# Kernel tuning notes

Measured on AMD Instinct MI355X. Metric: run time of the kernel, lower is better.

The kernel has to match this reference:

```python
"""One layer of a chunk-causal hybrid streaming-encoder trunk (post-norm, DeepNorm).

Inputs: x (BATCH, SEQ, D_MODEL) float32 plus per-layer parameters stacked on a
leading DEPTH axis. Output: (BATCH, SEQ, D_MODEL).

Per layer:
  proj = h @ w_in  (one combined projection, columns partitioned among
         [SSD z | SSD x,B,C | SSD dt | FoX q | FoX k | FoX v | FoX forget logits |
          merge gate SSD | merge gate FoX])
  y_ssd = Mamba-2 SSD (causal depthwise conv on x/B/C, grouped B/C, chunked scan,
          D skip, SiLU(z) gate, grouped RMSNorm)
  y_att = forgetting attention (softmax logits + sum_{s<j<=t} log f_j, causal)
  mix   = (sigmoid(g_ssd) * y_ssd @ w_proj_ssd + sigmoid(g_att) * y_att @ w_proj_att) @ w_out
  h     = LayerNorm(alpha * h + mix)
  h     = LayerNorm(alpha * h + ConvFFN(h)),  ConvFFN = SwiGLU with causal width-3
          depthwise conv between up-projection and activation.
"""
import math
import jax, jax.numpy as jnp
from jax import lax
import numpy as np

D_MODEL = 4096
BATCH = 2
SEQ = 4096
DEPTH = 1

CHUNK = 64

SSD_EXPAND = 2
D_INNER = SSD_EXPAND * D_MODEL
SSD_HEAD_DIM = 64
SSD_HEADS = D_INNER // SSD_HEAD_DIM
SSD_STATE = 128
SSD_GROUPS = 8
SSD_HEADS_PER_GROUP = SSD_HEADS // SSD_GROUPS
SSD_CONV = 4
SSD_CONV_DIM = D_INNER + 2 * SSD_GROUPS * SSD_STATE

FOX_HEAD_DIM = 128
FOX_HEADS = D_MODEL // FOX_HEAD_DIM
D_ATT = FOX_HEADS * FOX_HEAD_DIM
Q_BLOCK = 128

D_FF = ((8 * D_MODEL // 3 + 255) // 256) * 256
FFN_CONV = 3

ALPHA = (2.0 * DEPTH) ** 0.25
BETA = (8.0 * DEPTH) ** -0.25
LN_EPS = 1e-5
RMS_EPS = 1e-5

IN_SIZES = (D_INNER, SSD_CONV_DIM, SSD_HEADS, D_ATT, D_ATT, D_ATT, FOX_HEADS, D_MODEL, D_MODEL)
D_IN_PROJ = sum(IN_SIZES)
IN_SPLITS = tuple(int(s) for s in np.cumsum(IN_SIZES)[:-1])


def _layer_norm(x, g, b):
    xf = x.astype(jnp.float32)
    mu = jnp.mean(xf, axis=-1, keepdims=True)
    xc = xf - mu
    var = jnp.mean(xc * xc, axis=-1, keepdims=True)
    out = xc * lax.rsqrt(var + LN_EPS) * g.astype(jnp.float32) + b.astype(jnp.float32)
    return out.astype(x.dtype)


def _causal_dwconv(x, w, b):
    k_width = w.shape[0]
    length = x.shape[1]
    xp = jnp.pad(x, ((0, 0), (k_width - 1, 0), (0, 0)))
    out = b
    for k in range(k_width):
        out = out + w[k] * xp[:, k:k + length]
    return out


def _ssd_branch(z, xbc, dt_raw, conv_w, conv_b, dt_bias, a_log, d_skip, norm_w):
    bsz, length, _ = z.shape
    nc = length // CHUNK
    G, R, P, N = SSD_GROUPS, SSD_HEADS_PER_GROUP, SSD_HEAD_DIM, SSD_STATE
    f32 = jnp.float32
    xbc = jax.nn.silu(_causal_dwconv(xbc, conv_w, conv_b))
    xs, bm, cm = jnp.split(xbc, [D_INNER, D_INNER + G * N], axis=-1)
    xs = xs.astype(f32).reshape(bsz, length, G, R, P)
    bm = bm.astype(f32).reshape(bsz, nc, CHUNK, G, N)
    cm = cm.astype(f32).reshape(bsz, nc, CHUNK, G, N)
    dt = jax.nn.softplus(dt_raw.astype(f32) + dt_bias.astype(f32)).reshape(bsz, length, G, R)
    a = -jnp.exp(a_log.astype(f32)).reshape(G, R)
    da = (dt * a).reshape(bsz, nc, CHUNK, G, R)
    xdt = (xs * dt[..., None]).reshape(bsz, nc, CHUNK, G, R, P)
    acs = jnp.cumsum(da, axis=2)
    seg = acs[:, :, :, None] - acs[:, :, None, :]
    tri = jnp.tril(jnp.ones((CHUNK, CHUNK), dtype=bool))[None, None, :, :, None, None]
    lmat = jnp.exp(jnp.where(tri, seg, -jnp.inf))
    cb = jnp.einsum("bclgn,bcsgn->bclsg", cm, bm)
    y_diag = jnp.einsum("bclsg,bclsgr,bcsgrp->bclgrp", cb, lmat, xdt)
    decay_to_end = jnp.exp(acs[:, :, -1:] - acs)
    states = jnp.einsum("bcsgn,bcsgr,bcsgrp->bcgrpn", bm, decay_to_end, xdt)
    chunk_decay = jnp.exp(acs[:, :, -1])

    def step(h, inp):
        s_c, d_c = inp
        return d_c[..., None, None] * h + s_c, h

    h0 = jnp.zeros((bsz, G, R, P, N), f32)
    _, prev = lax.scan(step, h0, (jnp.moveaxis(states, 1, 0), jnp.moveaxis(chunk_decay, 1, 0)))
    prev = jnp.moveaxis(prev, 0, 1)
    y_off = jnp.einsum("bclgn,bcgrpn,bclgr->bclgrp", cm, prev, jnp.exp(acs))
    y = (y_diag + y_off).reshape(bsz, length, G, R, P) + d_skip.astype(f32).reshape(G, R)[..., None] * xs
    y = y.reshape(bsz, length, D_INNER) * jax.nn.silu(z.astype(f32))
    yg = y.reshape(bsz, length, G, D_INNER // G)
    yg = yg * lax.rsqrt(jnp.mean(yg * yg, axis=-1, keepdims=True) + RMS_EPS)
    return (yg.reshape(bsz, length, D_INNER) * norm_w.astype(f32)).astype(z.dtype)


def _fox_branch(q, k, v, f_logit):
    bsz, length, _ = q.shape
    H, Dh = FOX_HEADS, FOX_HEAD_DIM
    scale = 1.0 / math.sqrt(Dh)
    q = q.reshape(bsz, length, H, Dh).transpose(0, 2, 1, 3)
    k = k.reshape(bsz, length, H, Dh).transpose(0, 2, 1, 3)
    v = v.reshape(bsz, length, H, Dh).transpose(0, 2, 1, 3)
    logf = jax.nn.log_sigmoid(f_logit.astype(jnp.float32))
    fcum = jnp.cumsum(logf, axis=1).transpose(0, 2, 1)
    outs = []
    for i in range(length // Q_BLOCK):
        lo, hi = i * Q_BLOCK, (i + 1) * Q_BLOCK
        s = jnp.einsum("bhqd,bhkd->bhqk", q[:, :, lo:hi], k[:, :, :hi],
                       preferred_element_type=jnp.float32) * scale
        s = s + fcum[:, :, lo:hi, None] - fcum[:, :, None, :hi]
        mask = (lo + jnp.arange(Q_BLOCK))[:, None] >= jnp.arange(hi)[None, :]
        p = jax.nn.softmax(jnp.where(mask, s, -jnp.inf), axis=-1)
        outs.append(jnp.einsum("bhqk,bhkd->bhqd", p.astype(v.dtype), v[:, :, :hi]))
    o = jnp.concatenate(outs, axis=2)
    return o.transpose(0, 2, 1, 3).reshape(bsz, length, D_ATT)


def setup_inputs(seed: int = 0) -> dict:
    key = jax.random.key(seed)
    ks = jax.random.split(key, 24)
    f32 = jnp.float32

    def nrm(k, shape, scale):
        return scale * jax.random.normal(k, shape, f32)

    dt0 = jnp.exp(jax.random.uniform(ks[4], (DEPTH, SSD_HEADS), f32,
                                     minval=math.log(1e-3), maxval=math.log(1e-1)))
    dt_bias = dt0 + jnp.log(-jnp.expm1(-dt0))
    a_log = jnp.log(jax.random.uniform(ks[5], (DEPTH, SSD_HEADS), f32, minval=1.0, maxval=16.0))
    return {
        "x": nrm(ks[0], (BATCH, SEQ, D_MODEL), 1.0),
        "w_in": nrm(ks[1], (DEPTH, D_MODEL, D_IN_PROJ), D_MODEL ** -0.5),
        "ssd_conv_w": nrm(ks[2], (DEPTH, SSD_CONV, SSD_CONV_DIM), SSD_CONV ** -0.5),
        "ssd_conv_b": nrm(ks[3], (DEPTH, SSD_CONV_DIM), 0.01),
        "ssd_dt_bias": dt_bias,
        "ssd_a_log": a_log,
        "ssd_d": 1.0 + nrm(ks[6], (DEPTH, SSD_HEADS), 0.01),
        "ssd_norm_w": 1.0 + nrm(ks[7], (DEPTH, D_INNER), 0.01),
        "fox_f_bias": 3.0 + nrm(ks[8], (DEPTH, FOX_HEADS), 0.5),
        "gate_bias": nrm(ks[9], (DEPTH, 2, D_MODEL), 0.01),
        "w_proj_ssd": nrm(ks[10], (DEPTH, D_INNER, D_MODEL), D_INNER ** -0.5),
        "w_proj_att": nrm(ks[11], (DEPTH, D_ATT, D_MODEL), D_ATT ** -0.5),
        "w_out": nrm(ks[12], (DEPTH, D_MODEL, D_MODEL), BETA * D_MODEL ** -0.5),
        "ln1_g": 1.0 + nrm(ks[13], (DEPTH, D_MODEL), 0.01),
        "ln1_b": nrm(ks[14], (DEPTH, D_MODEL), 0.01),
        "w_up": nrm(ks[15], (DEPTH, D_MODEL, 2 * D_FF), D_MODEL ** -0.5),
        "ffn_conv_w": nrm(ks[16], (DEPTH, FFN_CONV, 2 * D_FF), FFN_CONV ** -0.5),
        "ffn_conv_b": nrm(ks[17], (DEPTH, 2 * D_FF), 0.01),
        "w_down": nrm(ks[18], (DEPTH, D_FF, D_MODEL), BETA * D_FF ** -0.5),
        "ln2_g": 1.0 + nrm(ks[19], (DEPTH, D_MODEL), 0.01),
        "ln2_b": nrm(ks[20], (DEPTH, D_MODEL), 0.01),
    }


def reference(x, w_in, ssd_conv_w, ssd_conv_b, ssd_dt_bias, ssd_a_log, ssd_d, ssd_norm_w,
              fox_f_bias, gate_bias, w_proj_ssd, w_proj_att, w_out, ln1_g, ln1_b,
              w_up, ffn_conv_w, ffn_conv_b, w_down, ln2_g, ln2_b):
    h = x
    for layer in range(DEPTH):
        proj = jnp.einsum("bld,de->ble", h, w_in[layer])
        z, xbc, dt_raw, q, k, v, f_logit, g_ssd, g_att = jnp.split(proj, IN_SPLITS, axis=-1)
        y_ssd = _ssd_branch(z, xbc, dt_raw, ssd_conv_w[layer], ssd_conv_b[layer],
                            ssd_dt_bias[layer], ssd_a_log[layer], ssd_d[layer], ssd_norm_w[layer])
        y_att = _fox_branch(q, k, v, f_logit + fox_f_bias[layer])
        merged = (jax.nn.sigmoid(g_ssd + gate_bias[layer, 0]) * jnp.einsum("ble,ed->bld", y_ssd, w_proj_ssd[layer])
                  + jax.nn.sigmoid(g_att + gate_bias[layer, 1]) * jnp.einsum("ble,ed->bld", y_att, w_proj_att[layer]))
        mix = jnp.einsum("bld,de->ble", merged, w_out[layer])
        h = _layer_norm(ALPHA * h + mix, ln1_g[layer], ln1_b[layer])
        u = _causal_dwconv(jnp.einsum("bld,df->blf", h, w_up[layer]), ffn_conv_w[layer], ffn_conv_b[layer])
        val, gate = jnp.split(u, 2, axis=-1)
        f = jnp.einsum("blf,fd->bld", jax.nn.silu(gate) * val, w_down[layer])
        h = _layer_norm(ALPHA * h + f, ln2_g[layer], ln2_b[layer])
    return h
```

## Files before the change

### kernel.hip

```cpp
#include <hip/hip_runtime.h>
#include <cstdio>
#include <cstdint>

#ifndef PROBE_MASK
#define PROBE_MASK 0
#endif
#ifndef MK_ONE_LAUNCH
#define MK_ONE_LAUNCH 1
#endif

namespace cfg {
constexpr int D_MODEL = 4096, BATCH = 2, SEQ = 4096, T = BATCH * SEQ;
constexpr int D_INNER = 8192, SSD_P = 64, SSD_H = 128, SSD_N = 128, SSD_G = 8, SSD_R = 16, CONV_DIM = 10240;
constexpr int FOX_HD = 128, FOX_H = 32, D_ATT = 4096, D_FF = 11008;
constexpr int OFF_DT = 18432, OFF_Q = 18560, OFF_F = 30848, OFF_GS = 30880, NPROJ = 39072;
constexpr int PZ = 0, PXBC = 8192, PQ = 18432, PK = 22528, PV = 26624, PGS = 30720, PGA = 34816, LDP = 38912, PSMALL = 38912, NWIN = 39168;
constexpr int KM = 12288;
constexpr int NSLAB = 8, KSLAB = 512;
constexpr float ALPHA = 1.189207115002721f;
constexpr float LN_EPS = 1e-5f, RMS_EPS = 1e-5f;
constexpr size_t MiB = 1u << 20;
constexpr size_t WS_CTL = 0, CTL_ZERO_BYTES = 1 * MiB;
constexpr size_t WS_XB = 1 * MiB, WS_WIN = 65 * MiB, WS_WP = 371 * MiB, WS_WO = 467 * MiB, WS_WUP = 499 * MiB, WS_WD = 671 * MiB;
constexpr size_t WS_PROJ = 757 * MiB, WS_DTF = 1365 * MiB, WS_XACT = 1429 * MiB, WS_DTV = 1589 * MiB, WS_LC = 1593 * MiB, WS_CT = 1594 * MiB, WS_SSQ = 1595 * MiB;
constexpr size_t WS_AM = 1603 * MiB, WS_M1 = 1795 * MiB, WS_MG = 1923 * MiB, WS_H1 = 1987 * MiB, WS_H1B = 2115 * MiB, WS_END = 2179 * MiB;
constexpr size_t WS_U = WS_PROJ, WS_ACT = WS_PROJ + 344 * MiB;
static_assert(WS_WIN + (size_t)NWIN * D_MODEL * 2 == WS_WP && WS_WP + (size_t)D_MODEL * KM * 2 == WS_WO && WS_WUP + (size_t)2 * D_FF * D_MODEL * 2 == WS_WD && WS_WD + (size_t)D_MODEL * D_FF * 2 == WS_PROJ, "ws map (weights)");
static_assert(WS_PROJ + (size_t)T * LDP * 2 == WS_DTF && WS_DTF + (size_t)NSLAB * T * 256 * 4 == WS_XACT && WS_XACT + (size_t)T * CONV_DIM * 2 == WS_DTV && WS_AM + (size_t)T * KM * 2 == WS_M1, "ws map (activations)");
static_assert(WS_ACT + (size_t)T * D_FF * 2 <= WS_DTF && WS_U + (size_t)T * 2 * D_FF * 2 == WS_ACT, "u/act overlay proj");
constexpr int CW_BAR = 4096;
}
using namespace cfg;

#define LAS __attribute__((address_space(3)))
#define GAS __attribute__((address_space(1)))
typedef unsigned short bf16;
typedef short bf16x8 __attribute__((ext_vector_type(8)));
typedef float f32x4 __attribute__((ext_vector_type(4)));
typedef float f32x2 __attribute__((ext_vector_type(2)));
typedef unsigned u32x4 __attribute__((ext_vector_type(4)));
typedef unsigned u32x2 __attribute__((ext_vector_type(2)));
#define LDS_WAIT() asm volatile("s_waitcnt lgkmcnt(0)" ::: "memory")
#define VM_WAIT() asm volatile("s_waitcnt vmcnt(0)" ::: "memory")

__device__ __forceinline__ unsigned cvt_pk_bf16(float lo, float hi) { unsigned r; asm volatile("v_cvt_pk_bf16_f32 %0, %1, %2" : "=v"(r) : "v"(lo), "v"(hi)); return r; }
__device__ __forceinline__ float bf_lo(unsigned w) { return __uint_as_float(w << 16); }
__device__ __forceinline__ float bf_hi(unsigned w) { return __uint_as_float(w & 0xffff0000u); }
__device__ __forceinline__ float bf2f(bf16 b) { return __uint_as_float(((unsigned)b) << 16); }
__device__ __forceinline__ float silu_f(float x) { return x / (1.f + __expf(-x)); }
__device__ __forceinline__ float sigmoid_f(float x) { return 1.f / (1.f + __expf(-x)); }
__device__ __forceinline__ float softplus_f(float x) { return x > 20.f ? x : log1pf(__expf(x)); }
__device__ __forceinline__ float logsigmoid_f(float x) { return fminf(x, 0.f) - log1pf(__expf(-fabsf(x))); }

namespace pg8 {
constexpr int BM = 256, BK = 64, HALF = 128, HTB = HALF * BK * 2, STAGE_BYTES = 8 * HTB, NXCD = 8, WGM = 8;
__host__ __device__ __forceinline__ int lds_byte(int r, int c) { const int st = (r >> 4) * 2 + (c >> 5), rr = r & 15, cc = c & 31, ob = rr * 64 + cc * 2; return st * 1024 + (ob ^ (((ob >> 9) & 1) << 5)); }
__host__ __device__ __forceinline__ void stage_rc(int b, int& R, int& C) { const int st = b / 1024, sb = b % 1024, swz = sb ^ (((sb >> 9) & 1) << 5); R = (st >> 1) * 16 + swz / 64; C = (st & 1) * 32 + (swz % 64) / 2; }
__host__ __device__ __forceinline__ int perm32(int rho) { const int n = rho >> 4, i = rho & 15; return 8 * (i >> 2) + 4 * n + (i & 3); }

struct Unit { int pm, pn, ka; };
struct Gemm { const bf16* A; const bf16* Bt; int lda, ldb, K; };

struct StaticOrder {
    int nM, nN, nwg, G, c;
    __host__ __device__ void init(int M, int N, int G_, int c_) { nM = M / BM; nN = N / BM; nwg = nM * nN; G = G_; c = c_; }
    __host__ __device__ bool next(int i, Unit& u) const {
        const long L = (long)i * G + c; if (L >= nwg) return false;
        int wgid = (int)L; { const int q = nwg / NXCD, r = nwg % NXCD, xcd = wgid % NXCD, off = wgid / NXCD; wgid = (xcd < r ? xcd * (q + 1) : r * (q + 1) + (xcd - r) * q) + off; }
        const int nig = WGM * nN, gid = wgid / nig, fm = gid * WGM, gsz = (nM - fm) < WGM ? (nM - fm) : WGM;
        u.pm = fm + ((wgid % nig) % gsz); u.pn = (wgid % nig) / gsz; u.ka = 0; return true;
    }
    __device__ __forceinline__ void a_ready(const Unit&) const {}
    __device__ __forceinline__ void done(const Unit&) const {}
};
struct SplitKOrder {
    int nM, nS, kslab, G, c;
    __host__ __device__ bool next(int i, Unit& u) const { const long L = (long)i * G + c; if (L >= (long)nM * nS) return false; u.pm = (int)(L % nM); u.pn = 0; u.ka = (int)(L / nM) * kslab; return true; }
    __device__ __forceinline__ void a_ready(const Unit&) const {}
    __device__ __forceinline__ void done(const Unit&) const {}
};

struct EpiStoreBf16 {
    static constexpr bool PERM = true;
    bf16* O; int ldc;
    __device__ __forceinline__ void operator()(const f32x4 (&acc)[2][2][4][2], const Unit& u, int wr, int wc, int fr, int fq) const {
        const int row0 = u.pm * BM + wr * 64 + fr, col0 = u.pn * BM + wc * 32 + 8 * fq;
#pragma unroll
        for (int ai = 0; ai < 2; ++ai)
#pragma unroll
            for (int m = 0; m < 4; ++m) { bf16* rowp = O + (size_t)(row0 + ai * HALF + m * 16) * ldc + col0;
#pragma unroll
                for (int bj = 0; bj < 2; ++bj) { const f32x4 v0 = acc[ai][bj][m][0], v1 = acc[ai][bj][m][1];
                    u32x4 w; w.x = cvt_pk_bf16(v0[0], v0[1]); w.y = cvt_pk_bf16(v0[2], v0[3]); w.z = cvt_pk_bf16(v1[0], v1[1]); w.w = cvt_pk_bf16(v1[2], v1[3]);
                    *(u32x4*)(rowp + bj * HALF) = w; } }
    }
};
struct EpiSlabF32 {
    static constexpr bool PERM = false;
    float* C; int kslab; size_t slab_stride;
    __device__ __forceinline__ void operator()(const f32x4 (&acc)[2][2][4][2], const Unit& u, int wr, int wc, int fr, int fq) const {
        float* base = C + (size_t)(u.ka / kslab) * slab_stride;
        const int row0 = u.pm * BM + wr * 64 + fr, col0 = wc * 32 + 4 * fq;
#pragma unroll
        for (int ai = 0; ai < 2; ++ai)
#pragma unroll
            for (int m = 0; m < 4; ++m) { float* rowp = base + (size_t)(row0 + ai * HALF + m * 16) * 256 + col0;
#pragma unroll
                for (int bj = 0; bj < 2; ++bj)
#pragma unroll
                    for (int n = 0; n < 2; ++n) *(f32x4*)(rowp + bj * HALF + n * 16) = acc[ai][bj][m][n]; }
    }
};
struct EpiGate1 {
    static constexpr bool PERM = false;
    const bf16* proj; const float* gb; float* M1;
    __device__ __forceinline__ void operator()(const f32x4 (&acc)[2][2][4][2], const Unit& u, int wr, int wc, int fr, int fq) const {
        const int row0 = u.pm * BM + wr * 64 + fr, col0 = u.pn * BM + wc * 32 + 4 * fq;
        f32x4 bv[2][2];
#pragma unroll
        for (int bj = 0; bj < 2; ++bj)
#pragma unroll
            for (int n = 0; n < 2; ++n) bv[bj][n] = *(const f32x4*)(gb + col0 + bj * HALF + n * 16);
#pragma unroll
        for (int ai = 0; ai < 2; ++ai)
#pragma unroll
            for (int m = 0; m < 4; ++m) { const size_t r = (size_t)(row0 + ai * HALF + m * 16);
#pragma unroll
                for (int bj = 0; bj < 2; ++bj)
#pragma unroll
                    for (int n = 0; n < 2; ++n) { const int c = col0 + bj * HALF + n * 16; const u32x2 g = *(const u32x2*)(proj + r * LDP + PGS + c);
                        f32x4 o; o[0] = sigmoid_f(bf_lo(g.x) + bv[bj][n][0]) * acc[ai][bj][m][n][0]; o[1] = sigmoid_f(bf_hi(g.x) + bv[bj][n][1]) * acc[ai][bj][m][n][1];
                        o[2] = sigmoid_f(bf_lo(g.y) + bv[bj][n][2]) * acc[ai][bj][m][n][2]; o[3] = sigmoid_f(bf_hi(g.y) + bv[bj][n][3]) * acc[ai][bj][m][n][3];
                        *(f32x4*)(M1 + r * D_MODEL + c) = o; } }
    }
};
struct EpiGate2 {
    static constexpr bool PERM = true;
    const bf16* proj; const float* gb; const float* M1; bf16* MG;
    __device__ __forceinline__ void operator()(const f32x4 (&acc)[2][2][4][2], const Unit& u, int wr, int wc, int fr, int fq) const {
        const int row0 = u.pm * BM + wr * 64 + fr, col0 = u.pn * BM + wc * 32 + 8 * fq;
#pragma unroll
        for (int ai = 0; ai < 2; ++ai)
#pragma unroll
            for (int m = 0; m < 4; ++m) { const size_t r = (size_t)(row0 + ai * HALF + m * 16);
#pragma unroll
                for (int bj = 0; bj < 2; ++bj) { const int c = col0 + bj * HALF;
                    const u32x4 g = *(const u32x4*)(proj + r * LDP + PGA + c); const f32x4 b0 = *(const f32x4*)(gb + c), b1 = *(const f32x4*)(gb + c + 4);
                    const f32x4 p0 = *(const f32x4*)(M1 + r * D_MODEL + c), p1 = *(const f32x4*)(M1 + r * D_MODEL + c + 4);
                    const f32x4 v0 = acc[ai][bj][m][0], v1 = acc[ai][bj][m][1];
                    const float o0 = p0[0] + sigmoid_f(bf_lo(g.x) + b0[0]) * v0[0], o1 = p0[1] + sigmoid_f(bf_hi(g.x) + b0[1]) * v0[1];
                    const float o2 = p0[2] + sigmoid_f(bf_lo(g.y) + b0[2]) * v0[2], o3 = p0[3] + sigmoid_f(bf_hi(g.y) + b0[3]) * v0[3];
                    const float o4 = p1[0] + sigmoid_f(bf_lo(g.z) + b1[0]) * v1[0], o5 = p1[1] + sigmoid_f(bf_hi(g.z) + b1[1]) * v1[1];
                    const float o6 = p1[2] + sigmoid_f(bf_lo(g.w) + b1[2]) * v1[2], o7 = p1[3] + sigmoid_f(bf_hi(g.w) + b1[3]) * v1[3];
                    u32x4 w; w.x = cvt_pk_bf16(o0, o1); w.y = cvt_pk_bf16(o2, o3); w.z = cvt_pk_bf16(o4, o5); w.w = cvt_pk_bf16(o6, o7);
                    *(u32x4*)(MG + r * D_MODEL + c) = w; } }
    }
};
struct EpiResid {
    static constexpr bool PERM = false;
    const float* base; float* out;
    __device__ __forceinline__ void operator()(const f32x4 (&acc)[2][2][4][2], const Unit& u, int wr, int wc, int fr, int fq) const {
        const int row0 = u.pm * BM + wr * 64 + fr, col0 = u.pn * BM + wc * 32 + 4 * fq;
#pragma unroll
        for (int ai = 0; ai < 2; ++ai)
#pragma unroll
            for (int m = 0; m < 4; ++m) { const size_t off = (size_t)(row0 + ai * HALF + m * 16) * D_MODEL + col0;
#pragma unroll
                for (int bj = 0; bj < 2; ++bj)
#pragma unroll
                    for (int n = 0; n < 2; ++n) { const f32x4 bs = *(const f32x4*)(base + off + bj * HALF + n * 16); *(f32x4*)(out + off + bj * HALF + n * 16) = bs * ALPHA + acc[ai][bj][m][n]; } }
    }
};

template <class Epi, class Sched, bool ALIGN_EPI>
__device__ __forceinline__ void gemm_phase(LAS unsigned char* lds, const Gemm g, const Sched& S, const Epi& E) {
    const int tid = threadIdx.x, wid = __builtin_amdgcn_readfirstlane(tid >> 6), lane = tid & 63, wr = wid >> 2, wc = wid & 3, fr = lane & 15, fq = lane >> 4;
    const int nt = g.K / BK;
    unsigned voffA[2], voffB[2];
#pragma unroll
    for (int i = 0; i < 2; ++i) { int R, C; stage_rc(tid * 16 + i * 8192, R, C); const int Rb = Epi::PERM ? ((R & ~31) + perm32(R & 31)) : R;
        voffA[i] = (unsigned)(R * g.lda + C) * 2u; voffB[i] = (unsigned)(Rb * g.ldb + C) * 2u; }
    const size_t kstep = (size_t)(BK * 2);
    const size_t hA = (size_t)HALF * g.lda * 2, hB = (size_t)HALF * g.ldb * 2;
    const unsigned ldsw = (unsigned)wid * 1024u;
    const int aoff = lds_byte(wr * 64 + fr, fq * 8), boff = lds_byte(wc * 32 + fr, fq * 8);
#define PG8_SA(b, h) (((b) * 2 + (h)) * HTB)
#define PG8_SB(b, h) ((4 + (b) * 2 + (h)) * HTB)
#define PG8_STAGE(bufoff, gbase, voff) do { _Pragma("unroll") for (int _i = 0; _i < 2; ++_i) \
        __builtin_amdgcn_global_load_lds((const unsigned*)((const char*)(gbase) + (voff)[_i]), (LAS unsigned*)(lds + (bufoff) + ldsw + _i * 8192), 16, 0, 0); } while (0)
#define PG8_LDA(dst, b, h) do { _Pragma("unroll") for (int m = 0; m < 4; ++m) _Pragma("unroll") for (int k = 0; k < 2; ++k) dst[m][k] = *(const LAS bf16x8*)(lds + PG8_SA(b, h) + aoff + m * 2048 + k * 1024); } while (0)
#define PG8_LDB(dst, b, h) do { _Pragma("unroll") for (int n = 0; n < 2; ++n) _Pragma("unroll") for (int k = 0; k < 2; ++k) dst[n][k] = *(const LAS bf16x8*)(lds + PG8_SB(b, h) + boff + n * 2048 + k * 1024); } while (0)
#define PG8_MMA(ai, bj, At, Bt) do { __builtin_amdgcn_s_setprio(1); _Pragma("unroll") for (int m = 0; m < 4; ++m) _Pragma("unroll") for (int n = 0; n < 2; ++n) _Pragma("unroll") for (int k = 0; k < 2; ++k) \
        acc[ai][bj][m][n] = __builtin_amdgcn_mfma_f32_16x16x32_bf16(Bt[n][k], At[m][k], acc[ai][bj][m][n], 0, 0, 0); __builtin_amdgcn_s_setprio(0); } while (0)
#define PG8_WAIT_V(n) asm volatile("s_waitcnt vmcnt(" #n ")" ::: "memory")
#define PG8_WAIT_L(n) asm volatile("s_waitcnt lgkmcnt(" #n ")" ::: "memory")
#define PG8_BAR __builtin_amdgcn_s_barrier()
#define PG8_SCHED __builtin_amdgcn_sched_barrier(0)
    Unit cur, nxt; int ui = 0;
    if (!S.next(0, cur)) return;
    f32x4 acc[2][2][4][2];
#pragma unroll
    for (int a = 0; a < 2; ++a)
#pragma unroll
        for (int b = 0; b < 2; ++b)
#pragma unroll
            for (int m = 0; m < 4; ++m)
#pragma unroll
                for (int n = 0; n < 2; ++n) acc[a][b][m][n] = (f32x4){0.f, 0.f, 0.f, 0.f};
    bf16x8 At[4][2], B0[2][2], B1[2][2];
    const char* cA = (const char*)g.A + (size_t)cur.pm * 2 * hA + (size_t)cur.ka * 2; const char* cB = (const char*)g.Bt + (size_t)cur.pn * 2 * hB + (size_t)cur.ka * 2;
    S.a_ready(cur);
    PG8_STAGE(PG8_SB(0, 0), cB, voffB); PG8_STAGE(PG8_SB(0, 1), cB + hB, voffB); PG8_STAGE(PG8_SA(0, 0), cA, voffA); PG8_STAGE(PG8_SA(0, 1), cA + hA, voffA);
    if (wr == 1) PG8_BAR;
    PG8_WAIT_V(2); PG8_BAR;
    PG8_STAGE(PG8_SB(1, 0), cB + kstep, voffB); PG8_STAGE(PG8_SA(1, 0), cA + kstep, voffA); PG8_STAGE(PG8_SB(1, 1), cB + hB + kstep, voffB);
    PG8_WAIT_V(6); PG8_BAR;
    for (;;) {
        const bool has_next = S.next(ui + 1, nxt);
        const char* nA = has_next ? (const char*)g.A + (size_t)nxt.pm * 2 * hA + (size_t)nxt.ka * 2 : cA; const char* nB = has_next ? (const char*)g.Bt + (size_t)nxt.pn * 2 * hB + (size_t)nxt.ka * 2 : cB;
        for (int t = 0; t < nt; t += 2) {
            const bool last = (t == nt - 2);
            const char* a1 = cA + (size_t)(t + 1) * kstep;
            const char* a2 = last ? nA : cA + (size_t)(t + 2) * kstep; const char* b2 = last ? nB : cB + (size_t)(t + 2) * kstep;
            const char* a3 = a2 + kstep; const char* b3 = b2 + kstep;
            if (last && has_next) S.a_ready(nxt);
            PG8_LDB(B0, 0, 0); PG8_LDB(B1, 0, 1); PG8_SCHED; PG8_LDA(At, 0, 0); PG8_STAGE(PG8_SA(1, 1), a1 + hA, voffA);
            PG8_WAIT_V(8); PG8_WAIT_L(0); PG8_BAR; PG8_MMA(0, 0, At, B0); PG8_MMA(0, 1, At, B1); PG8_BAR; PG8_SCHED;
            PG8_LDA(At, 0, 1); PG8_STAGE(PG8_SB(0, 0), b2, voffB); PG8_STAGE(PG8_SB(0, 1), b2 + hB, voffB); PG8_STAGE(PG8_SA(0, 0), a2, voffA);
            PG8_WAIT_V(8); PG8_WAIT_L(0); PG8_BAR; PG8_MMA(1, 0, At, B0); PG8_MMA(1, 1, At, B1); PG8_BAR; PG8_SCHED;
            PG8_LDB(B0, 1, 0); PG8_LDB(B1, 1, 1); PG8_SCHED; PG8_LDA(At, 1, 0); PG8_STAGE(PG8_SA(0, 1), a2 + hA, voffA);
            PG8_WAIT_V(8); PG8_WAIT_L(0); PG8_BAR; PG8_MMA(0, 0, At, B0); PG8_MMA(0, 1, At, B1); PG8_BAR; PG8_SCHED;
            PG8_LDA(At, 1, 1); PG8_STAGE(PG8_SB(1, 0), b3, voffB); PG8_STAGE(PG8_SB(1, 1), b3 + hB, voffB); PG8_STAGE(PG8_SA(1, 0), a3, voffA);
            PG8_WAIT_V(8); PG8_WAIT_L(0); PG8_BAR; PG8_MMA(1, 0, At, B0); PG8_MMA(1, 1, At, B1); PG8_BAR; PG8_SCHED;
        }
        if constexpr (ALIGN_EPI) { if (wr == 0) PG8_BAR; }
        E(acc, cur, wr, wc, fr, fq); S.done(cur);
        if (!has_next) break;
#pragma unroll
        for (int a = 0; a < 2; ++a)
#pragma unroll
            for (int b = 0; b < 2; ++b)
#pragma unroll
                for (int m = 0; m < 4; ++m)
#pragma unroll
                    for (int n = 0; n < 2; ++n) acc[a][b][m][n] = (f32x4){0.f, 0.f, 0.f, 0.f};
        cur = nxt; cA = nA; cB = nB; ++ui;
        if constexpr (ALIGN_EPI) { if (wr == 1) PG8_BAR; }
    }
    PG8_WAIT_V(0);
    if constexpr (!ALIGN_EPI) { if (wr == 0) PG8_BAR; }
    PG8_BAR;
#undef PG8_SA
#undef PG8_SB
#undef PG8_STAGE
#undef PG8_LDA
#undef PG8_LDB
#undef PG8_MMA
#undef PG8_WAIT_V
#undef PG8_WAIT_L
#undef PG8_BAR
#undef PG8_SCHED
}
}

#define XB_TMO      128
#define XB_XCNT(j)  (256  + 64 * (j))
#define XB_XSUB(j)  (1280 + 64 * (j))
#define XB_XGEN(j)  (2304 + 64 * (j))
#define XB_TOP      3328
#define XB_TOPGEN   3392
#define XCD_BAR_WORDS 3456
#define XB_SPIN_CAP (1u << 20)
__device__ __forceinline__ unsigned xb_ld(unsigned* p)              { return __hip_atomic_load(p, __ATOMIC_RELAXED, __HIP_MEMORY_SCOPE_AGENT); }
__device__ __forceinline__ unsigned xb_add(unsigned* p, unsigned v) { return __hip_atomic_fetch_add(p, v, __ATOMIC_RELAXED, __HIP_MEMORY_SCOPE_AGENT); }
__device__ __forceinline__ unsigned xb_xcc_id() { return (unsigned)__builtin_amdgcn_s_getreg((3 << 11) | 20) & 0xFu; }
#define XB_SPIN(cond, bar) do { unsigned _sp = 0; while (cond) { __builtin_amdgcn_s_sleep(1); \
    if ((++_sp & 255u) == 0u) { if (xb_ld(&(bar)[XB_TMO])) break; if (_sp > XB_SPIN_CAP) { atomicAdd(&(bar)[XB_TMO], 1u); break; } } } } while (0)
struct XcdBarrier { unsigned* bar; unsigned x; volatile LAS unsigned* st; };
__device__ __forceinline__ XcdBarrier xcd_barrier_post(unsigned* bar, volatile LAS unsigned* st) {
    XcdBarrier b; b.bar = bar; b.x = xb_xcc_id(); b.st = st;
    if (threadIdx.x == 0) (void)xb_add(&bar[XB_XCNT(b.x)], 1u);
    return b;
}
__device__ __forceinline__ void xcd_barrier_complete(unsigned* bar, unsigned x, unsigned& nloc, unsigned& nx) {
    const unsigned G = gridDim.x * gridDim.y * gridDim.z;
    unsigned sum, cnt, mine, sp = 0u;
    for (;;) {
        sum = 0u; cnt = 0u; mine = 0u;
#pragma unroll
        for (unsigned j = 0; j < 16; ++j) { const unsigned c = xb_ld(&bar[XB_XCNT(j)]); sum += c; cnt += (c > 0u) ? 1u : 0u; mine = (j == x) ? c : mine; }
        if (sum == G) break;
        __builtin_amdgcn_s_sleep(1);
        if ((++sp & 255u) == 0u) { if (xb_ld(&bar[XB_TMO])) break; if (sp > XB_SPIN_CAP) { atomicAdd(&bar[XB_TMO], 1u); break; } }
    }
    nloc = mine > 0u ? mine : 1u; nx = cnt > 0u ? cnt : 1u;
}
__device__ __forceinline__ void xcd_barrier(const XcdBarrier& b) {
    asm volatile("s_waitcnt vmcnt(0)" ::: "memory");
    __syncthreads();
    if (threadIdx.x == 0) {
        unsigned* bar = b.bar;
        __builtin_amdgcn_s_waitcnt(0);
        unsigned nloc = b.st[0], nx = b.st[1];
        if (nloc == 0u) { xcd_barrier_complete(bar, b.x, nloc, nx); b.st[0] = nloc; b.st[1] = nx; }
        const unsigned old = xb_add(&bar[XB_XSUB(b.x)], 1u);
        const unsigned gen = old / nloc;
        if (old + 1u == (gen + 1u) * nloc) {
            __builtin_amdgcn_fence(__ATOMIC_RELEASE, "agent");
            asm volatile("s_waitcnt vmcnt(0)" ::: "memory");
            const unsigned og = xb_add(&bar[XB_TOP], 1u);
            const unsigned tg = og / nx;
            if (og + 1u == (tg + 1u) * nx) xb_add(&bar[XB_TOPGEN], 1u);
            else XB_SPIN(xb_ld(&bar[XB_TOPGEN]) == tg, bar);
            __builtin_amdgcn_fence(__ATOMIC_ACQUIRE, "agent");
            xb_add(&bar[XB_XGEN(b.x)], 1u);
            asm volatile("s_waitcnt vmcnt(0)" ::: "memory");
        } else {
            XB_SPIN(xb_ld(&bar[XB_XGEN(b.x)]) == gen, bar);
            __builtin_amdgcn_fence(__ATOMIC_ACQUIRE, "agent");
            asm volatile("s_waitcnt vmcnt(0)" ::: "memory");
        }
    }
    __syncthreads();
}

constexpr int NWAVES = 8;
constexpr int RING_BYTES = 131072, MISC_OFF = RING_BYTES + 320, LDS_BYTES = 147456;
struct Params {
    const float* in[21]; float* out; unsigned char* ws; int ph_lo, ph_hi;
};
struct Frame {
    LAS unsigned char* lds; int tid, lane, wave, G, gw, ngw;
    const float *x, *w_in, *conv_w, *conv_b, *dt_bias, *a_log, *ssd_d, *norm_w, *f_bias, *gate_bias, *w_pssd, *w_patt, *w_out, *ln1_g, *ln1_b, *w_up, *fconv_w, *fconv_b, *w_down, *ln2_g, *ln2_b;
    float* out;
    bf16 *XB, *WIN, *WP, *WO, *WUP, *WD, *PROJ, *XACT, *AM, *MG, *H1B, *U, *ACT;
    float *DTF, *DTV, *LC, *CT, *SSQ, *M1, *H1;
};

__device__ __forceinline__ void transpose_item(const float* __restrict__ W, int N, int k0, int n0, bf16* dst, int ldt, const float* kscale, LAS float* scr, int lane) {
    float v[32];
#pragma unroll
    for (int i = 0; i < 32; ++i) { const int kk = 2 * i + (lane >> 5); v[i] = __builtin_nontemporal_load(W + (size_t)(k0 + kk) * N + n0 + (lane & 31)); }
    if (kscale) {
#pragma unroll
        for (int i = 0; i < 32; ++i) { const int kk = 2 * i + (lane >> 5); v[i] *= kscale[k0 + kk]; } }
#pragma unroll
    for (int i = 0; i < 32; ++i) { const int kk = 2 * i + (lane >> 5); scr[kk * 33 + (lane & 31)] = v[i]; }
    LDS_WAIT();
    const int c = lane & 7;
#pragma unroll
    for (int j = 0; j < 4; ++j) { const int n = (lane >> 3) + 8 * j; const LAS float* s = scr + (8 * c) * 33 + n;
        u32x4 o; o.x = cvt_pk_bf16(s[0 * 33], s[1 * 33]); o.y = cvt_pk_bf16(s[2 * 33], s[3 * 33]); o.z = cvt_pk_bf16(s[4 * 33], s[5 * 33]); o.w = cvt_pk_bf16(s[6 * 33], s[7 * 33]);
        *(u32x4*)(dst + (size_t)n * ldt + 8 * c) = o; }
    LDS_WAIT();
}
__device__ __forceinline__ int win_row(int n) {
    return n < OFF_DT ? n : (n < OFF_Q ? PSMALL + (n - OFF_DT) : (n < OFF_F ? n - 128 : (n < OFF_GS ? PSMALL + 128 + (n - OFF_F) : n - 160)));
}
__device__ __forceinline__ void p0_prologue(Frame& F) {
    LAS float* scr = (LAS float*)(F.lds + F.wave * 16384);
    constexpr int I_IN = (D_MODEL / 64) * (NPROJ / 32), I_PS = (D_INNER / 64) * (D_MODEL / 32), I_PA = (D_ATT / 64) * (D_MODEL / 32), I_O = (D_MODEL / 64) * (D_MODEL / 32);
    constexpr int I_UP = (D_MODEL / 64) * (2 * D_FF / 32), I_DN = (D_FF / 64) * (D_MODEL / 32);
    constexpr int NITEMS = I_IN + I_PS + I_PA + I_O + I_UP + I_DN;
    for (int it = F.gw; it < NITEMS; it += F.ngw) {
        int r = it;
        if (r < I_IN) { const int nb = NPROJ / 32, kb = r / nb, n0 = (r % nb) * 32; transpose_item(F.w_in, NPROJ, kb * 64, n0, F.WIN + (size_t)win_row(n0) * D_MODEL + kb * 64, D_MODEL, nullptr, scr, F.lane); continue; } r -= I_IN;
        if (r < I_PS) { const int nb = D_MODEL / 32, kb = r / nb, n0 = (r % nb) * 32; transpose_item(F.w_pssd, D_MODEL, kb * 64, n0, F.WP + (size_t)n0 * KM + kb * 64, KM, F.norm_w, scr, F.lane); continue; } r -= I_PS;
        if (r < I_PA) { const int nb = D_MODEL / 32, kb = r / nb, n0 = (r % nb) * 32; transpose_item(F.w_patt, D_MODEL, kb * 64, n0, F.WP + (size_t)n0 * KM + D_INNER + kb * 64, KM, nullptr, scr, F.lane); continue; } r -= I_PA;
        if (r < I_O) { const int nb = D_MODEL / 32, kb = r / nb, n0 = (r % nb) * 32; transpose_item(F.w_out, D_MODEL, kb * 64, n0, F.WO + (size_t)n0 * D_MODEL + kb * 64, D_MODEL, nullptr, scr, F.lane); continue; } r -= I_O;
        if (r < I_UP) { const int nb = 2 * D_FF / 32, kb = r / nb, n0 = (r % nb) * 32; transpose_item(F.w_up, 2 * D_FF, kb * 64, n0, F.WUP + (size_t)n0 * D_MODEL + kb * 64, D_MODEL, nullptr, scr, F.lane); continue; } r -= I_UP;
        { const int nb = D_MODEL / 32, kb = r / nb, n0 = (r % nb) * 32; transpose_item(F.w_down, D_MODEL, kb * 64, n0, F.WD + (size_t)n0 * D_FF + kb * 64, D_FF, nullptr, scr, F.lane); }
    }
    const size_t gt = (size_t)F.gw * 64 + F.lane, nth = (size_t)F.ngw * 64;
    for (size_t i = gt; i < (size_t)T * D_MODEL / 8; i += nth) { const f32x4 a = *(const f32x4*)(F.x + i * 8), b = *(const f32x4*)(F.x + i * 8 + 4);
        u32x4 w; w.x = cvt_pk_bf16(a[0], a[1]); w.y = cvt_pk_bf16(a[2], a[3]); w.z = cvt_pk_bf16(b[0], b[1]); w.w = cvt_pk_bf16(b[2], b[3]); *(u32x4*)(F.XB + i * 8) = w; }
}

__device__ __forceinline__ void unpack8(const u32x4 w, float (&v)[8]) { v[0] = bf_lo(w.x); v[1] = bf_hi(w.x); v[2] = bf_lo(w.y); v[3] = bf_hi(w.y); v[4] = bf_lo(w.z); v[5] = bf_hi(w.z); v[6] = bf_lo(w.w); v[7] = bf_hi(w.w); }
__device__ __forceinline__ void p2_conv_item(Frame& F, int item) {
    const int tb = item / 20, cb = item % 20, t0 = tb * 16, c0 = cb * 512 + F.lane * 8;
    const bool first = (t0 & (SEQ - 1)) == 0;
    const bf16* src = F.PROJ + (size_t)t0 * LDP + PXBC + c0;
    u32x4 rw[19];
#pragma unroll
    for (int i = 0; i < 3; ++i) rw[i] = first ? (u32x4){0u, 0u, 0u, 0u} : *(const u32x4*)(src - (3 - i) * (size_t)LDP);
#pragma unroll
    for (int i = 0; i < 16; ++i) rw[3 + i] = *(const u32x4*)(src + (size_t)i * LDP);
    float w[4][8], bs[8];
#pragma unroll
    for (int k = 0; k < 4; ++k) { const f32x4 a = *(const f32x4*)(F.conv_w + k * CONV_DIM + c0), b = *(const f32x4*)(F.conv_w + k * CONV_DIM + c0 + 4);
#pragma unroll
        for (int j = 0; j < 4; ++j) { w[k][j] = a[j]; w[k][4 + j] = b[j]; } }
    { const f32x4 a = *(const f32x4*)(F.conv_b + c0), b = *(const f32x4*)(F.conv_b + c0 + 4);
#pragma unroll
      for (int j = 0; j < 4; ++j) { bs[j] = a[j]; bs[4 + j] = b[j]; } }
    float x0[8], x1[8], x2[8], x3[8];
    unpack8(rw[0], x0); unpack8(rw[1], x1); unpack8(rw[2], x2);
#pragma unroll
    for (int i = 0; i < 16; ++i) {
        unpack8(rw[3 + i], x3);
        float o[8];
#pragma unroll
        for (int j = 0; j < 8; ++j) { float a = bs[j]; a = fmaf(w[0][j], x0[j], a); a = fmaf(w[1][j], x1[j], a); a = fmaf(w[2][j], x2[j], a); a = fmaf(w[3][j], x3[j], a); o[j] = silu_f(a); x0[j] = x1[j]; x1[j] = x2[j]; x2[j] = x3[j]; }
        u32x4 q; q.x = cvt_pk_bf16(o[0], o[1]); q.y = cvt_pk_bf16(o[2], o[3]); q.z = cvt_pk_bf16(o[4], o[5]); q.w = cvt_pk_bf16(o[6], o[7]);
        *(u32x4*)(F.XACT + (size_t)(t0 + i) * CONV_DIM + c0) = q;
    }
}
__device__ __forceinline__ void p2_dt_item(Frame& F, int item) {
#pragma unroll
    for (int j = 0; j < 8; ++j) { const int e = item * 512 + j * 64 + F.lane, t = e >> 7, h = e & 127; float s = 0.f;
#pragma unroll
        for (int ks = 0; ks < NSLAB; ++ks) s += F.DTF[((size_t)ks * T + t) * 256 + h];
        F.DTV[(size_t)t * SSD_H + h] = softplus_f(s + F.dt_bias[h]); }
}
__device__ __forceinline__ void p2_fcum_item(Frame& F, int item) {
    const int b = item >> 6, c = item & 63, t = b * SEQ + c * 64 + F.lane;
#pragma unroll 1
    for (int h4 = 0; h4 < FOX_H; h4 += 4) {
        f32x4 s = (f32x4){0.f, 0.f, 0.f, 0.f};
#pragma unroll
        for (int ks = 0; ks < NSLAB; ++ks) s += *(const f32x4*)(F.DTF + ((size_t)ks * T + t) * 256 + 128 + h4);
#pragma unroll
        for (int j = 0; j < 4; ++j) { float v = logsigmoid_f(s[j] + F.f_bias[h4 + j]);
#pragma unroll
            for (int o = 1; o < 64; o <<= 1) { const float u = __shfl_up(v, o); if (F.lane >= o) v += u; }
            F.LC[(size_t)(b * FOX_H + h4 + j) * SEQ + c * 64 + F.lane] = v;
            if (F.lane == 63) F.CT[(b * FOX_H + h4 + j) * 64 + c] = v; }
    }
}
__device__ __forceinline__ void p2_prep(Frame& F) {
    constexpr int N_FC = BATCH * 64, N_CONV = (T / 16) * 20, N_DT = T * SSD_H / 512;
    for (int it = F.gw; it < N_FC + N_CONV + N_DT; it += F.ngw) {
        if (it < N_FC) p2_fcum_item(F, it); else if (it < N_FC + N_CONV) p2_conv_item(F, it - N_FC); else p2_dt_item(F, it - N_FC - N_CONV);
    }
}

__device__ __forceinline__ void p5_norm(Frame& F) {
    for (int t = F.gw; t < T; t += F.ngw) {
        const f32x4 q = *(const f32x4*)(F.SSQ + (size_t)t * 256 + F.lane * 4);
        float s0 = (q[0] + q[1]) + (q[2] + q[3]);
#pragma unroll
        for (int o = 1; o < 8; o <<= 1) s0 += __shfl_xor(s0, o);
        const float r0 = rsqrtf(s0 * (1.f / 1024.f) + RMS_EPS);
        bf16* row = F.AM + (size_t)t * KM + F.lane * 8;
        u32x4 rw[16];
#pragma unroll
        for (int j = 0; j < 16; ++j) rw[j] = *(const u32x4*)(row + j * 512);
#pragma unroll
        for (int j = 0; j < 16; ++j) { const int g = j >> 1; const float r = __shfl(r0, g * 8);
            u32x4 w = rw[j]; float v[8]; unpack8(w, v);
            w.x = cvt_pk_bf16(v[0] * r, v[1] * r); w.y = cvt_pk_bf16(v[2] * r, v[3] * r); w.z = cvt_pk_bf16(v[4] * r, v[5] * r); w.w = cvt_pk_bf16(v[6] * r, v[7] * r);
            *(u32x4*)(row + j * 512) = w; }
    }
}

__device__ __forceinline__ float wave_sum(float v) {
#pragma unroll
    for (int o = 1; o < 64; o <<= 1) v += __shfl_xor(v, o);
    return v;
}
template <bool WITH_BF16> __device__ __forceinline__ void ln_rows(Frame& F, const float* src, const float* g, const float* b, float* dst, bf16* dstb) {
    f32x4 nx[16];
    if (F.gw < T) { const f32x4* xr = (const f32x4*)(src + (size_t)F.gw * D_MODEL) + F.lane;
#pragma unroll
        for (int j = 0; j < 16; ++j) nx[j] = xr[64 * j]; }
    for (int t = F.gw; t < T; t += F.ngw) {
        f32x4 v[16]; float s = 0.f;
#pragma unroll
        for (int j = 0; j < 16; ++j) { v[j] = nx[j]; s += (v[j][0] + v[j][1]) + (v[j][2] + v[j][3]); }
        if (t + F.ngw < T) { const f32x4* xr = (const f32x4*)(src + (size_t)(t + F.ngw) * D_MODEL) + F.lane;
#pragma unroll
            for (int j = 0; j < 16; ++j) nx[j] = xr[64 * j]; }
        const float mean = wave_sum(s) * (1.f / D_MODEL); float q = 0.f;
#pragma unroll
        for (int j = 0; j < 16; ++j) { v[j] = v[j] - mean; q += (v[j][0] * v[j][0] + v[j][1] * v[j][1]) + (v[j][2] * v[j][2] + v[j][3] * v[j][3]); }
        const float rstd = rsqrtf(wave_sum(q) * (1.f / D_MODEL) + LN_EPS);
#pragma unroll
        for (int j = 0; j < 16; ++j) { const int c = (64 * j + F.lane) * 4; const f32x4 gg = *(const f32x4*)(g + c), bb = *(const f32x4*)(b + c); const f32x4 o = v[j] * rstd * gg + bb;
            *(f32x4*)(dst + (size_t)t * D_MODEL + c) = o;
            if (WITH_BF16) { u32x2 w; w.x = cvt_pk_bf16(o[0], o[1]); w.y = cvt_pk_bf16(o[2], o[3]); *(u32x2*)(dstb + (size_t)t * D_MODEL + c) = w; } }
    }
}

__device__ __forceinline__ void p11_act_item(Frame& F, int item) {
    const int tb = item / 43, cb = item % 43, t0 = tb * 16, c0 = cb * 256 + F.lane * 4;
    const bool first = (t0 & (SEQ - 1)) == 0;
    const bf16* src = F.U + (size_t)t0 * (2 * D_FF) + c0;
    u32x2 rv[18], rg[18];
#pragma unroll
    for (int i = 0; i < 2; ++i) { rv[i] = first ? (u32x2){0u, 0u} : *(const u32x2*)(src - (2 - i) * (size_t)(2 * D_FF)); rg[i] = first ? (u32x2){0u, 0u} : *(const u32x2*)(src - (2 - i) * (size_t)(2 * D_FF) + D_FF); }
#pragma unroll
    for (int i = 0; i < 16; ++i) { rv[2 + i] = *(const u32x2*)(src + (size_t)i * (2 * D_FF)); rg[2 + i] = *(const u32x2*)(src + (size_t)i * (2 * D_FF) + D_FF); }
    f32x4 wv[3], wg[3];
#pragma unroll
    for (int k = 0; k < 3; ++k) { wv[k] = *(const f32x4*)(F.fconv_w + k * 2 * D_FF + c0); wg[k] = *(const f32x4*)(F.fconv_w + k * 2 * D_FF + D_FF + c0); }
    const f32x4 bv = *(const f32x4*)(F.fconv_b + c0), bg = *(const f32x4*)(F.fconv_b + D_FF + c0);
    auto up4 = [](const u32x2 w) { return (f32x4){bf_lo(w.x), bf_hi(w.x), bf_lo(w.y), bf_hi(w.y)}; };
    f32x4 v0 = up4(rv[0]), v1 = up4(rv[1]), g0 = up4(rg[0]), g1 = up4(rg[1]);
#pragma unroll
    for (int i = 0; i < 16; ++i) {
        const f32x4 v2 = up4(rv[2 + i]), g2 = up4(rg[2 + i]);
        const f32x4 cv = bv + wv[0] * v0 + wv[1] * v1 + wv[2] * v2, cg = bg + wg[0] * g0 + wg[1] * g1 + wg[2] * g2;
        u32x2 w; w.x = cvt_pk_bf16(silu_f(cg[0]) * cv[0], silu_f(cg[1]) * cv[1]); w.y = cvt_pk_bf16(silu_f(cg[2]) * cv[2], silu_f(cg[3]) * cv[3]);
        *(u32x2*)(F.ACT + (size_t)(t0 + i) * D_FF + c0) = w;
        v0 = v1; v1 = v2; g0 = g1; g1 = g2;
    }
}

namespace ssd {
typedef float f32x16 __attribute__((ext_vector_type(16)));
typedef LAS char* lptr;
constexpr int PCM = 272, PBM = 272, PBT = 144, PXT = 144, PHB = 272;
constexpr int O_CM = 0, O_BM = O_CM + 64 * PCM, O_BT = O_BM + 64 * PBM, O_XT = O_BT + 128 * PBT, O_HB = O_XT + 64 * PXT, O_VEC = O_HB + 64 * PHB, SSD_LDS = O_VEC + 1024;
constexpr int V_DT = 0, V_ACS = 256, V_W = 512, V_E = 768;
__device__ __forceinline__ int crow(int r, int hi) { return (r & 3) + 8 * (r >> 2) + 4 * hi; }
__device__ __forceinline__ void tr_block_write(const u32x4 (&blk)[8], lptr base, int pitch, int cg, int tg) {
#pragma unroll
    for (int j = 0; j < 8; ++j) {
        u32x4 o;
#pragma unroll
        for (int m = 0; m < 4; ++m) { const unsigned a = blk[2 * m][j >> 1], b = blk[2 * m + 1][j >> 1];
            o[m] = (j & 1) ? ((a >> 16) | (b & 0xffff0000u)) : ((a & 0xffffu) | (b << 16)); }
        *(LAS u32x4*)(base + (cg * 8 + j) * pitch + tg * 16) = o;
    }
}
struct Pre { u32x4 nat[4]; u32x4 blk[8]; float dtr; };
__device__ __forceinline__ void loads(Pre& P, const bf16* XACT, const float* DTV, size_t t0, int h, int g, int tid, int wid, int lane) {
    const int rowA = tid >> 4, ch = tid & 15;
    const bf16* cm = XACT + (t0 + rowA) * CONV_DIM + D_INNER + SSD_G * SSD_N + g * SSD_N + ch * 8;
    const bf16* bm = XACT + (t0 + rowA) * CONV_DIM + D_INNER + g * SSD_N + ch * 8;
    P.nat[0] = *(const u32x4*)cm; P.nat[1] = *(const u32x4*)(cm + 32 * (size_t)CONV_DIM); P.nat[2] = *(const u32x4*)bm; P.nat[3] = *(const u32x4*)(bm + 32 * (size_t)CONV_DIM);
    if (wid == 4) { const int cg = lane >> 3, tg = lane & 7; const bf16* p = XACT + (t0 + tg * 8) * CONV_DIM + h * SSD_P + cg * 8;
#pragma unroll
        for (int i = 0; i < 8; ++i) P.blk[i] = *(const u32x4*)(p + (size_t)i * CONV_DIM); }
    else if (wid == 5 || wid == 6) { const int idx = (wid - 5) * 64 + lane, cg = idx >> 3, tg = idx & 7; const bf16* p = XACT + (t0 + tg * 8) * CONV_DIM + D_INNER + g * SSD_N + cg * 8;
#pragma unroll
        for (int i = 0; i < 8; ++i) P.blk[i] = *(const u32x4*)(p + (size_t)i * CONV_DIM); }
    else if (wid == 7) P.dtr = DTV[(t0 + lane) * SSD_H + h];
}
__device__ __forceinline__ bf16x8 pack8f(const float (&v)[8]) { u32x4 w = {cvt_pk_bf16(v[0], v[1]), cvt_pk_bf16(v[2], v[3]), cvt_pk_bf16(v[4], v[5]), cvt_pk_bf16(v[6], v[7])}; return *reinterpret_cast<bf16x8*>(&w); }
__device__ __forceinline__ void phase(lptr lds, const bf16* PROJ, const bf16* XACT, const float* DTV, const float* a_log, const float* dskip, bf16* AM, float* SSQ, int G, int bx) {
    const int tid = threadIdx.x, wid = __builtin_amdgcn_readfirstlane(tid >> 6), lane = tid & 63, r32 = lane & 31, hi = lane >> 5;
    const LAS float* vec = (const LAS float*)(lds + O_VEC);
    for (int bh = bx; bh < BATCH * SSD_H; bh += G) {
        const int b = bh / SSD_H, h = bh % SSD_H, g = h / SSD_R;
        const float a = -__expf(a_log[h]), dsk = dskip[h];
        const size_t row0 = (size_t)b * SEQ;
        f32x16 st = {};
        Pre P;
        loads(P, XACT, DTV, row0, h, g, tid, wid, lane);
        for (int c = 0; c < SEQ / 64; ++c) {
            const size_t t0 = row0 + (size_t)c * 64;
            { const int rowA = tid >> 4, ch = tid & 15;
              *(LAS u32x4*)(lds + O_CM + rowA * PCM + ch * 16) = P.nat[0]; *(LAS u32x4*)(lds + O_CM + (rowA + 32) * PCM + ch * 16) = P.nat[1];
              *(LAS u32x4*)(lds + O_BM + rowA * PBM + ch * 16) = P.nat[2]; *(LAS u32x4*)(lds + O_BM + (rowA + 32) * PBM + ch * 16) = P.nat[3]; }
            if (wid == 4) tr_block_write(P.blk, lds + O_XT, PXT, lane >> 3, lane & 7);
            else if (wid == 5 || wid == 6) { const int idx = (wid - 5) * 64 + lane; tr_block_write(P.blk, lds + O_BT, PBT, idx >> 3, idx & 7); }
            else if (wid == 7) { const float dtv = P.dtr; float acs = dtv * a;
#pragma unroll
                for (int o = 1; o < 64; o <<= 1) { const float u = __shfl_up(acs, o); if (lane >= o) acs += u; }
                const float a63 = __shfl(acs, 63);
                LAS float* vw = (LAS float*)(lds + O_VEC);
                vw[V_DT / 4 + lane] = dtv; vw[V_ACS / 4 + lane] = acs; vw[V_W / 4 + lane] = __expf(a63 - acs) * dtv; vw[V_E / 4 + lane] = __expf(acs); }
            { const int nt = wid & 3, pt = wid >> 2; lptr hb = lds + O_HB + (32 * pt + r32) * PHB + (32 * nt + 4 * hi) * 2;
#pragma unroll
              for (int q = 0; q < 4; ++q) { u32x2 w; w.x = cvt_pk_bf16(st[4 * q], st[4 * q + 1]); w.y = cvt_pk_bf16(st[4 * q + 2], st[4 * q + 3]); *(LAS u32x2*)(hb + 16 * q) = w; } }
            LDS_WAIT(); __syncthreads();
            if (c + 1 < SEQ / 64) loads(P, XACT, DTV, t0 + 64, h, g, tid, wid, lane);
            if (wid < 4) {
                const int lt = wid & 1, pt2 = wid >> 1;
                const bf16* zp = PROJ + (t0 + 32 * lt + r32) * LDP + PZ + h * SSD_P + 32 * pt2 + 4 * hi;
                u32x2 zr[4];
#pragma unroll
                for (int q = 0; q < 4; ++q) zr[q] = *(const u32x2*)(zp + 8 * q);
                const float acsl = vec[V_ACS / 4 + 32 * lt + r32];
                bf16x8 gf[2][2];
                const lptr cmrow = lds + O_CM + (32 * lt + r32) * PCM + hi * 16;
#pragma unroll
                for (int s_ = 0; s_ < 2; ++s_) if (s_ <= lt) {
                    f32x16 cb = {};
                    const lptr bmrow = lds + O_BM + (32 * s_ + r32) * PBM + hi * 16;
#pragma unroll
                    for (int kk = 0; kk < 8; ++kk) cb = __builtin_amdgcn_mfma_f32_32x32x16_bf16(*(const LAS bf16x8*)(bmrow + kk * 32), *(const LAS bf16x8*)(cmrow + kk * 32), cb, 0, 0, 0);
                    float gv[16];
#pragma unroll
                    for (int q = 0; q < 4; ++q) { const f32x4 as4 = *(const LAS f32x4*)(vec + V_ACS / 4 + 32 * s_ + 8 * q + 4 * hi), dt4 = *(const LAS f32x4*)(vec + V_DT / 4 + 32 * s_ + 8 * q + 4 * hi);
#pragma unroll
                        for (int e = 0; e < 4; ++e) { const int srow = 32 * s_ + 8 * q + 4 * hi + e; gv[4 * q + e] = (srow <= 32 * lt + r32) ? cb[4 * q + e] * __expf(acsl - as4[e]) * dt4[e] : 0.f; } }
                    { float t8[8];
#pragma unroll
                      for (int e = 0; e < 8; ++e) t8[e] = gv[e];
                      gf[s_][0] = pack8f(t8);
#pragma unroll
                      for (int e = 0; e < 8; ++e) t8[e] = gv[8 + e];
                      gf[s_][1] = pack8f(t8); }
                }
                f32x16 y = {};
                { const lptr hbrow = lds + O_HB + (32 * pt2 + r32) * PHB + hi * 16;
#pragma unroll
                  for (int kk = 0; kk < 8; ++kk) y = __builtin_amdgcn_mfma_f32_32x32x16_bf16(*(const LAS bf16x8*)(hbrow + kk * 32), *(const LAS bf16x8*)(cmrow + kk * 32), y, 0, 0, 0); }
                { const float el = vec[V_E / 4 + 32 * lt + r32];
#pragma unroll
                  for (int r = 0; r < 16; ++r) y[r] *= el; }
                const lptr xtrow = lds + O_XT + (32 * pt2 + r32) * PXT + hi * 8;
#pragma unroll
                for (int s_ = 0; s_ < 2; ++s_) if (s_ <= lt) {
#pragma unroll
                    for (int s2 = 0; s2 < 2; ++s2) { const u32x2 lo = *(const LAS u32x2*)(xtrow + (32 * s_ + 16 * s2) * 2), hi2 = *(const LAS u32x2*)(xtrow + (32 * s_ + 16 * s2 + 8) * 2);
                        u32x4 aw = {lo.x, lo.y, hi2.x, hi2.y};
                        y = __builtin_amdgcn_mfma_f32_32x32x16_bf16(*reinterpret_cast<bf16x8*>(&aw), gf[s_][s2], y, 0, 0, 0); }
                }
                float ss = 0.f;
                bf16* op = AM + (t0 + 32 * lt + r32) * KM + h * SSD_P + 32 * pt2 + 4 * hi;
#pragma unroll
                for (int q = 0; q < 4; ++q) { float o4[4];
#pragma unroll
                    for (int e = 0; e < 4; ++e) { const int p = 32 * pt2 + 8 * q + 4 * hi + e; const float xs = bf2f(*(const LAS bf16*)(lds + O_XT + p * PXT + (32 * lt + r32) * 2));
                        const float zv = (e & 1) ? bf_hi(e < 2 ? zr[q].x : zr[q].y) : bf_lo(e < 2 ? zr[q].x : zr[q].y);
                        const float ov = (y[4 * q + e] + dsk * xs) * silu_f(zv); o4[e] = ov; ss += ov * ov; }
                    u32x2 w; w.x = cvt_pk_bf16(o4[0], o4[1]); w.y = cvt_pk_bf16(o4[2], o4[3]); *(u32x2*)(op + 8 * q) = w; }
                ss += __shfl_xor(ss, 32);
                if (hi == 0) SSQ[(t0 + 32 * lt + r32) * 256 + h * 2 + pt2] = ss;
            }
            { const int nt = wid & 3, pt = wid >> 2; const float cdec = vec[V_E / 4 + 63];
#pragma unroll
              for (int r = 0; r < 16; ++r) st[r] *= cdec;
              const lptr btrow = lds + O_BT + (32 * nt + r32) * PBT + hi * 16; const lptr xtrow = lds + O_XT + (32 * pt + r32) * PXT + hi * 16;
#pragma unroll
              for (int ks = 0; ks < 4; ++ks) { const u32x4 xr = *(const LAS u32x4*)(xtrow + ks * 32);
                  const f32x4 w0 = *(const LAS f32x4*)(vec + V_W / 4 + 16 * ks + 8 * hi), w1 = *(const LAS f32x4*)(vec + V_W / 4 + 16 * ks + 8 * hi + 4);
                  float xv[8]; unpack8(xr, xv);
#pragma unroll
                  for (int e = 0; e < 4; ++e) { xv[e] *= w0[e]; xv[4 + e] *= w1[e]; }
                  st = __builtin_amdgcn_mfma_f32_32x32x16_bf16(*(const LAS bf16x8*)(btrow + ks * 32), pack8f(xv), st, 0, 0, 0); } }
            LDS_WAIT(); __syncthreads();
        }
    }
}
}

namespace fox {
constexpr float SCALE = 0.08838834764831845f;
constexpr int NW = 8, QBLK = 32, KVBLK = 64, QB = NW * QBLK, D = 128;
constexpr int SHM_V = KVBLK * D * 2, SHM_K = KVBLK * D * 2;
constexpr int OFF_WS = 2 * SHM_V + 2 * SHM_K, OFF_BL = OFF_WS + NW * 64 * 4, OFF_PREF = OFF_BL + SEQ * 4, ATTN_LDS = OFF_PREF + 256;
constexpr float THR = 8.f;
typedef short s16x4 __attribute__((ext_vector_type(4)));
typedef float f32x16 __attribute__((ext_vector_type(16)));
typedef LAS char* lptr;
#define KSWZ(row, colB) ((row) * 256 + ((colB) ^ (((row) & 7) << 4)))
#define SBAR() __builtin_amdgcn_sched_barrier(0)
__device__ __forceinline__ int v_st(int k, int c) { const int kk = (k & ~0xC) | ((k & 4) << 1) | ((k & 8) >> 1); return ((kk >> 3) * 4 + (c >> 5)) * 512 + ((kk & 7) * 32 + (c & 31)) * 2; }
__device__ __forceinline__ int v_rd_base(int lane) { return ((lane & 3) << 3) | (((lane >> 2) & 3) << 6) | (((lane >> 4) & 1) << 5) | (((lane >> 5) & 1) << 8); }
constexpr int v_rd_off(int d0, int ks, int half) { return d0 * 512 + ks * 4096 + half * 2048; }
__device__ __forceinline__ int crow(int r, int hi) { return (r & 3) + 8 * (r >> 2) + 4 * hi; }
__device__ __forceinline__ bf16x8 ld8(const bf16* p) { return *reinterpret_cast<const bf16x8*>(p); }
__device__ __forceinline__ void mask_tile(f32x16& p0, f32x16& p1, int dq) {
    const float NEG = -__builtin_inff();
#pragma unroll
    for (int r = 0; r < 16; ++r) { const int c = (r & 3) + 8 * (r >> 2); if (dq - c < 0) p0[r] = NEG; if (dq - c - 32 < 0) p1[r] = NEG; }
}
__device__ __forceinline__ void partialSM(f32x16& p0, f32x16& p1, float& m_reg, float& mn, float& alpha) {
    float pmax = p0[0];
#pragma unroll
    for (int r = 1; r < 16; ++r) pmax = fmaxf(pmax, p0[r]);
#pragma unroll
    for (int r = 0; r < 16; ++r) pmax = fmaxf(pmax, p1[r]);
    { auto rr = __builtin_amdgcn_permlane32_swap(__float_as_uint(pmax), __float_as_uint(pmax), false, false); pmax = fmaxf(__uint_as_float(rr[0]), __uint_as_float(rr[1])); }
    constexpr float C2 = 1.4426950408889634f * SCALE;
    if (__builtin_expect(__all((pmax - m_reg) * SCALE <= THR), 1)) { mn = m_reg; alpha = 1.f; }
    else { mn = fmaxf(m_reg, pmax); alpha = __builtin_amdgcn_exp2f((m_reg - mn) * C2); m_reg = mn; }
    const float mnL = -mn * C2;
#pragma unroll
    for (int r = 0; r < 16; ++r) p0[r] = fmaf(p0[r], C2, mnL);
#pragma unroll
    for (int r = 0; r < 16; ++r) p1[r] = fmaf(p1[r], C2, mnL);
#pragma unroll
    for (int r = 0; r < 16; ++r) p0[r] = __builtin_amdgcn_exp2f(p0[r]);
}
__device__ __forceinline__ void finishSM(f32x16& p0, f32x16& p1, float alpha, float& l_reg, bf16x8& pa0, bf16x8& pa1, bf16x8& pa2, bf16x8& pa3) {
#pragma unroll
    for (int r = 0; r < 16; ++r) p1[r] = __builtin_amdgcn_exp2f(p1[r]);
    float ps = 0;
#pragma unroll
    for (int r = 0; r < 16; ++r) ps += p0[r];
#pragma unroll
    for (int r = 0; r < 16; ++r) ps += p1[r];
    { auto rr = __builtin_amdgcn_permlane32_swap(__float_as_uint(ps), __float_as_uint(ps), false, false); ps = __uint_as_float(rr[0]) + __uint_as_float(rr[1]); }
    l_reg = l_reg * alpha + ps;
#define PK4(P, B_, OUT) do { unsigned a0 = cvt_pk_bf16(P[B_+0], P[B_+1]), a1 = cvt_pk_bf16(P[B_+2], P[B_+3]);                          \
        unsigned b0 = cvt_pk_bf16(P[B_+4], P[B_+5]), b1 = cvt_pk_bf16(P[B_+6], P[B_+7]);                                             \
        auto r0 = __builtin_amdgcn_permlane32_swap(a0, b0, false, false); auto r1 = __builtin_amdgcn_permlane32_swap(a1, b1, false, false); \
        u32x4 w = {r0[0], r1[0], r0[1], r1[1]}; OUT = *reinterpret_cast<bf16x8*>(&w); } while (0)
    PK4(p0, 0, pa0); PK4(p0, 8, pa1); PK4(p1, 0, pa2); PK4(p1, 8, pa3);
#undef PK4
}
template <int KB>
__device__ __forceinline__ void qkt(f32x16& p0, f32x16& p1, lptr K_lds, int r32, int hi, const bf16x8* qr, const LAS float* blk) {
    { const LAS f32x4* bp = (const LAS f32x4*)blk;
      const f32x4 a0 = bp[0], a1 = bp[2], a2 = bp[4], a3 = bp[6], c0 = bp[8], c1 = bp[10], c2 = bp[12], c3 = bp[14];
      p0 = (f32x16){a0[0], a0[1], a0[2], a0[3], a1[0], a1[1], a1[2], a1[3], a2[0], a2[1], a2[2], a2[3], a3[0], a3[1], a3[2], a3[3]};
      p1 = (f32x16){c0[0], c0[1], c0[2], c0[3], c1[0], c1[1], c1[2], c1[3], c2[0], c2[1], c2[2], c2[3], c3[0], c3[1], c3[2], c3[3]}; }
    lptr kb[4];
#pragma unroll
    for (int dd = 0; dd < 4; ++dd) kb[dd] = K_lds + KB * SHM_K + KSWZ(r32, (dd * 16 + hi * 8) * 2);
#pragma unroll
    for (int d0 = 0; d0 < 8; ++d0) { lptr a = kb[d0 & 3] + (d0 >> 2) * 128;
        bf16x8 b0 = *(const LAS bf16x8*)(a);
        bf16x8 b1 = *(const LAS bf16x8*)(a + 32 * 256);
        p0 = __builtin_amdgcn_mfma_f32_32x32x16_bf16(b0, qr[d0], p0, 0, 0, 0);
        p1 = __builtin_amdgcn_mfma_f32_32x32x16_bf16(b1, qr[d0], p1, 0, 0, 0); }
}
template <int VB>
__device__ __forceinline__ void pv_tile(f32x16* o, int vb0, bf16x8 pa0, bf16x8 pa1, bf16x8 pa2, bf16x8 pa3) {
#define TRRD(dst, off) asm volatile("ds_read_b64_tr_b16 %0, %1 offset:%2" : "=&v"(dst) : "v"(vb0), "i"(off) : "memory")
#define PV_D0(d0) do { s16x4 l0, l1, l2, l3, h0, h1, h2, h3; constexpr int b_ = VB * SHM_V + v_rd_off(d0, 0, 0); \
        TRRD(l0, b_); TRRD(h0, b_ + 2048); TRRD(l1, b_ + 4096); TRRD(h1, b_ + 6144); TRRD(l2, b_ + 8192); TRRD(h2, b_ + 10240); TRRD(l3, b_ + 12288); TRRD(h3, b_ + 14336); \
        asm volatile("s_waitcnt lgkmcnt(0)" ::: "memory"); SBAR();   \
        o[d0] = __builtin_amdgcn_mfma_f32_32x32x16_bf16(pa0, (bf16x8){l0[0], l0[1], l0[2], l0[3], h0[0], h0[1], h0[2], h0[3]}, o[d0], 0, 0, 0);   \
        o[d0] = __builtin_amdgcn_mfma_f32_32x32x16_bf16(pa1, (bf16x8){l1[0], l1[1], l1[2], l1[3], h1[0], h1[1], h1[2], h1[3]}, o[d0], 0, 0, 0);   \
        o[d0] = __builtin_amdgcn_mfma_f32_32x32x16_bf16(pa2, (bf16x8){l2[0], l2[1], l2[2], l2[3], h2[0], h2[1], h2[2], h2[3]}, o[d0], 0, 0, 0);   \
        o[d0] = __builtin_amdgcn_mfma_f32_32x32x16_bf16(pa3, (bf16x8){l3[0], l3[1], l3[2], l3[3], h3[0], h3[1], h3[2], h3[3]}, o[d0], 0, 0, 0); } while (0)
    PV_D0(0); PV_D0(1); PV_D0(2); PV_D0(3);
#undef PV_D0
#undef TRRD
}
struct BlockRef { const bf16* Q; const bf16* K; const bf16* V; bf16* O; int P0; };
struct Seam { bf16x8 qr[8]; bf16x8 st_v0, st_v1, st_k0, st_k1; };
#define ROWB(p, k0, half) ((const char*)((p) + (size_t)(k0) * LDP) + ((half) ? voff1 : voff0))
#define VMW() asm volatile("s_waitcnt vmcnt(0)" ::: "memory")
#define VMWN(n) asm volatile("s_waitcnt vmcnt(%0)" :: "i"(n) : "memory")
#define SLOAD_H(Kp, Vp, k0) do { S.st_v0 = ld8((const bf16*)ROWB(Vp, k0, 0)); S.st_v1 = ld8((const bf16*)ROWB(Vp, k0, 1)); S.st_k0 = ld8((const bf16*)ROWB(Kp, k0, 0)); S.st_k1 = ld8((const bf16*)ROWB(Kp, k0, 1)); } while (0)
#define SWRITE_HK(bf) do { *(LAS bf16x8*)(K_lds + (bf) * SHM_K + kws) = S.st_k0; *(LAS bf16x8*)(K_lds + (bf) * SHM_K + kws + 32 * 256) = S.st_k1; } while (0)
#define SWRITE_HV(bf) do { *(LAS bf16x8*)(V_lds + (bf) * SHM_V + vst0) = S.st_v0; *(LAS bf16x8*)(V_lds + (bf) * SHM_V + vst1) = S.st_v1; } while (0)
#define SWRITE_H(bf) do { SWRITE_HV(bf); SWRITE_HK(bf); } while (0)
__device__ __forceinline__ void prime(const BlockRef& cur, lptr lds, Seam& S) {
    const int tid = threadIdx.x, wid = __builtin_amdgcn_readfirstlane(tid >> 6), lane = tid & 63, r32 = lane & 31, hi = lane >> 5;
    const int sr = tid >> 4, sc = (tid & 15) * 8, kws = KSWZ(sr, sc * 2); lptr K_lds = lds + 2 * SHM_V;
    const unsigned voff0 = (unsigned)(sr * LDP + sc) * 2u, voff1 = voff0 + 32u * LDP * 2u;
#pragma unroll
    for (int d0 = 0; d0 < 8; ++d0) S.qr[d0] = ld8((const bf16*)((const char*)cur.Q + (unsigned)((wid * QBLK + r32) * LDP + hi * 8) * 2u + d0 * 32));
    SLOAD_H(cur.K, cur.V, 0); VMW(); SWRITE_HK(0);
    __syncthreads();
}
__device__ __forceinline__ void block(const BlockRef& cur, const BlockRef& nxt, lptr lds, Seam& S) {
    const int tid = threadIdx.x, wid = __builtin_amdgcn_readfirstlane(tid >> 6), lane = tid & 63, r32 = lane & 31, hi = lane >> 5;
    const int NT = (cur.P0 + QB) / KVBLK;
    const int qlo = cur.P0 + wid * QBLK, qm = qlo + r32 - 4 * hi;
    lptr V_lds = lds; lptr K_lds = lds + 2 * SHM_V;
    LAS float* ws = (LAS float*)(lds + OFF_WS) + wid * 64; LAS float* li_l = ws; LAS float* al_l = ws + 32;
    const LAS float* bl = (const LAS float*)(lds + OFF_BL) + 4 * hi;
    float m_reg = -1e30f, l_reg = 0; f32x16 o[4] = {};
    const int sr = tid >> 4, sc = (tid & 15) * 8, vst0 = v_st(sr, sc), vst1 = v_st(32 + sr, sc), kws = KSWZ(sr, sc * 2);
    const unsigned voff0 = (unsigned)(sr * LDP + sc) * 2u, voff1 = voff0 + 32u * LDP * 2u;
    const int vb0 = (int)(unsigned)(uintptr_t)V_lds + v_rd_base(lane);
    const bf16* Kh = cur.K; const bf16* Vh = cur.V;
#define RESC(a) do { if (__any((a) < 1.f)) { if (hi == 0) al_l[r32] = (a); asm volatile("s_waitcnt lgkmcnt(0)" ::: "memory");              \
                     for (int d_ = 0; d_ < 4; ++d_) for (int r = 0; r < 16; ++r) o[d_][r] *= al_l[crow(r, hi)]; } } while (0)
#define KBASE(t) ((t) * KVBLK)
#define MASKT(P0_, P1_, t) do { const int kb_ = KBASE(t); if (kb_ + KVBLK - 1 > qlo) mask_tile(P0_, P1_, qm - kb_); } while (0)
#define SEAM_K0() do { VMWN(8); SWRITE_HK(0); SBAR(); } while (0)
    f32x16 pA0, pA1, pB0, pB1; float mnA, mnB, alA, alB; bf16x8 pa0, pa1, pa2, pa3;
    SWRITE_HV(0); SBAR();
    if (NT > 1) SLOAD_H(Kh, Vh, KBASE(1));
    SBAR(); qkt<0>(pA0, pA1, K_lds, r32, hi, S.qr, bl + KBASE(0));
    MASKT(pA0, pA1, 0); partialSM(pA0, pA1, m_reg, mnA, alA);
    if (NT > 1) { VMW(); SWRITE_H(1); }
    __syncthreads();
#define HALF_STEP(PX0, PX1, mnX, alX, PY0, PY1, alY, t, KB, VB, SB) do {                                                      \
        SBAR(); qkt<KB>(PX0, PX1, K_lds, r32, hi, S.qr, bl + KBASE(t));                                                       \
        finishSM(PY0, PY1, alY, l_reg, pa0, pa1, pa2, pa3); SBAR();                                                           \
        if ((t) + 1 < NT) { SLOAD_H(Kh, Vh, KBASE((t) + 1)); SBAR(); }                                                        \
        pv_tile<VB>(o, vb0, pa0, pa1, pa2, pa3); MASKT(PX0, PX1, (t)); partialSM(PX0, PX1, m_reg, mnX, alX);                  \
        __syncthreads();                                                                                                      \
        if ((t) + 1 < NT) { VMW(); SWRITE_H(SB); }                                                                            \
        RESC(alX); __syncthreads(); } while (0)
    for (int t = 1; t + 1 < NT; t += 2) {
        HALF_STEP(pB0, pB1, mnB, alB, pA0, pA1, alA, t, 1, 0, 0);
        HALF_STEP(pA0, pA1, mnA, alA, pB0, pB1, alB, t + 1, 0, 1, 1);
    }
    SBAR(); qkt<1>(pB0, pB1, K_lds, r32, hi, S.qr, bl + KBASE(NT - 1)); SBAR();
    SLOAD_H(nxt.K, nxt.V, 0); SBAR();
#pragma unroll
    for (int d0 = 0; d0 < 8; ++d0) S.qr[d0] = ld8((const bf16*)((const char*)nxt.Q + (unsigned)((wid * QBLK + r32) * LDP + hi * 8) * 2u + d0 * 32));
    SBAR();
    finishSM(pA0, pA1, alA, l_reg, pa0, pa1, pa2, pa3); SBAR();
    pv_tile<0>(o, vb0, pa0, pa1, pa2, pa3);
    MASKT(pB0, pB1, NT - 1); partialSM(pB0, pB1, m_reg, mnB, alB); __syncthreads(); RESC(alB);
    finishSM(pB0, pB1, alB, l_reg, pa0, pa1, pa2, pa3); SBAR(); pv_tile<1>(o, vb0, pa0, pa1, pa2, pa3);
    SBAR(); SEAM_K0();
    if (hi == 0) li_l[r32] = l_reg; asm volatile("s_waitcnt lgkmcnt(0)" ::: "memory");
    float rli[16];
#pragma unroll
    for (int r = 0; r < 16; ++r) rli[r] = __builtin_amdgcn_rcpf(li_l[crow(r, hi)]);
    bf16* Ow = cur.O + (size_t)(wid * QBLK) * KM;
#pragma unroll
    for (int r = 0; r < 16; ++r) { const int orow = crow(r, hi);
#pragma unroll
        for (int d0 = 0; d0 < 4; ++d0) { const float v = o[d0][r] * rli[r];
            const float vn = __shfl_xor(v, 1);
            if ((r32 & 1) == 0) *(unsigned*)(Ow + (size_t)orow * KM + d0 * 32 + r32) = cvt_pk_bf16(v, vn); } }
    __syncthreads();
#undef RESC
#undef KBASE
#undef MASKT
#undef SEAM_K0
#undef HALF_STEP
}
#undef ROWB
#undef VMW
#undef VMWN
#undef SLOAD_H
#undef SWRITE_HK
#undef SWRITE_HV
#undef SWRITE_H
struct Item { int bh, qb0, qb1; };
__device__ __forceinline__ Item decode(int L) { Item it; it.bh = L >> 3; const int x = L & 7; it.qb0 = x; it.qb1 = 15 - x; return it; }
__device__ __forceinline__ BlockRef ref(const Item& it, int pass, const bf16* PROJ, bf16* AM) {
    const int qb = pass ? it.qb1 : it.qb0, b = it.bh / FOX_H, h = it.bh % FOX_H; BlockRef r;
    const size_t row0 = (size_t)b * SEQ;
    r.Q = PROJ + (row0 + (size_t)qb * QB) * LDP + PQ + h * D; r.K = PROJ + row0 * LDP + PK + h * D; r.V = PROJ + row0 * LDP + PV + h * D;
    r.O = AM + (row0 + (size_t)qb * QB) * KM + D_INNER + h * D; r.P0 = qb * QB; return r;
}
__device__ __forceinline__ void build_bias(lptr lds, const float* LCh) {
    const LAS float* pref = (const LAS float*)(lds + OFF_PREF); LAS float* bl = (LAS float*)(lds + OFF_BL);
    int s0 = threadIdx.x * 8; asm volatile("" : "+v"(s0));
    const float fref = LCh[SEQ / 2 - 1] + pref[(SEQ / 2 - 1) >> 6]; const float pc = pref[s0 >> 6];
    const f32x4 a = *(const f32x4*)(LCh + s0), b = *(const f32x4*)(LCh + s0 + 4);
    constexpr float IS = 1.f / SCALE;
    *(LAS f32x4*)(bl + s0) = (fref - (a + pc)) * IS; *(LAS f32x4*)(bl + s0 + 4) = (fref - (b + pc)) * IS;
}
__device__ __forceinline__ void build_pref(lptr lds, const float* CTh) {
    int lane = threadIdx.x; asm volatile("" : "+v"(lane));
    if (lane < 64) { const float v = CTh[lane]; float inc = v;
#pragma unroll
        for (int o = 1; o < 64; o <<= 1) { const float u = __shfl_up(inc, o); if (lane >= o) inc += u; }
        ((LAS float*)(lds + OFF_PREF))[lane] = inc - v; }
}
__device__ __forceinline__ void phase(lptr lds, const bf16* PROJ, const float* LC, const float* CT, bf16* AM, int G, int bx) {
    const int total = 8 * BATCH * FOX_H, stride = G;
    int L = (G % 8 == 0) ? (bx % 8) * (G / 8) + bx / 8 : bx;
    if (L >= total) return;
    Item it = decode(L); int pass = 0;
    BlockRef cur = ref(it, 0, PROJ, AM);
    Seam S;
    build_pref(lds, CT + it.bh * 64); __syncthreads();
    build_bias(lds, LC + (size_t)it.bh * SEQ);
    prime(cur, lds, S);
    for (;;) {
        const bool more_pass = pass == 0, more_item = L + stride < total, last = !more_pass && !more_item;
        Item itn = it; int passn = pass + 1, Ln = L;
        if (!more_pass) { passn = 0; Ln = more_item ? L + stride : L; itn = decode(Ln); }
        const BlockRef nxt = last ? cur : ref(itn, passn, PROJ, AM);
        block(cur, nxt, lds, S);
        if (last) break;
        if (itn.bh != it.bh) { build_pref(lds, CT + itn.bh * 64); __syncthreads(); build_bias(lds, LC + (size_t)itn.bh * SEQ); __syncthreads(); }
        cur = nxt; it = itn; pass = passn; L = Ln;
    }
}
#undef KSWZ
#undef SBAR
}

enum { PH_PROLOGUE = 0, PH_INPROJ, PH_PREP, PH_SSD, PH_ATTN, PH_NORM, PH_MERGE1, PH_MERGE2, PH_MIX, PH_LN1, PH_UP, PH_ACT, PH_DOWN, PH_LN2, PH_COUNT };

__global__ void __launch_bounds__(NWAVES * 64, 2) mk_fwd(Params p) {
    extern __shared__ __attribute__((aligned(16))) unsigned char lds_raw[];
    Frame F;
    F.lds = (LAS unsigned char*)lds_raw;
    volatile LAS unsigned* MISC = (volatile LAS unsigned*)(F.lds + MISC_OFF);
    F.tid = threadIdx.x; F.lane = F.tid & 63; F.wave = __builtin_amdgcn_readfirstlane(F.tid >> 6);
    F.G = gridDim.x; F.gw = blockIdx.x * NWAVES + F.wave; F.ngw = F.G * NWAVES;
    F.x = p.in[0]; F.w_in = p.in[1]; F.conv_w = p.in[2]; F.conv_b = p.in[3]; F.dt_bias = p.in[4]; F.a_log = p.in[5]; F.ssd_d = p.in[6]; F.norm_w = p.in[7]; F.f_bias = p.in[8]; F.gate_bias = p.in[9];
    F.w_pssd = p.in[10]; F.w_patt = p.in[11]; F.w_out = p.in[12]; F.ln1_g = p.in[13]; F.ln1_b = p.in[14]; F.w_up = p.in[15]; F.fconv_w = p.in[16]; F.fconv_b = p.in[17]; F.w_down = p.in[18]; F.ln2_g = p.in[19]; F.ln2_b = p.in[20];
    F.out = p.out;
    unsigned char* ws = p.ws;
    F.XB = (bf16*)(ws + WS_XB); F.WIN = (bf16*)(ws + WS_WIN); F.WP = (bf16*)(ws + WS_WP); F.WO = (bf16*)(ws + WS_WO); F.WUP = (bf16*)(ws + WS_WUP); F.WD = (bf16*)(ws + WS_WD);
    F.PROJ = (bf16*)(ws + WS_PROJ); F.XACT = (bf16*)(ws + WS_XACT); F.AM = (bf16*)(ws + WS_AM); F.MG = (bf16*)(ws + WS_MG); F.H1B = (bf16*)(ws + WS_H1B); F.U = (bf16*)(ws + WS_U); F.ACT = (bf16*)(ws + WS_ACT);
    F.DTF = (float*)(ws + WS_DTF); F.DTV = (float*)(ws + WS_DTV); F.LC = (float*)(ws + WS_LC); F.CT = (float*)(ws + WS_CT); F.SSQ = (float*)(ws + WS_SSQ); F.M1 = (float*)(ws + WS_M1); F.H1 = (float*)(ws + WS_H1);
    for (int u = F.tid; u < (LDS_BYTES - RING_BYTES) / 4; u += NWAVES * 64) ((LAS unsigned*)(F.lds + RING_BYTES))[u] = 0u;
    __syncthreads();
    const int lo = p.ph_lo, hi = p.ph_hi;
    XcdBarrier bar; bar.bar = (unsigned*)(ws + WS_CTL) + CW_BAR; bar.x = 0; bar.st = nullptr;
    if (hi - lo > 1) bar = xcd_barrier_post((unsigned*)(ws + WS_CTL) + CW_BAR, MISC + 8);
#define IN(k) (lo <= (k) && (k) < hi)
#define SEAM(k) do { if (IN(k) && IN((k) + 1)) xcd_barrier(bar); } while (0)

    if (IN(PH_PROLOGUE)) { {  p0_prologue(F);  } if (PROBE_MASK >> PH_PROLOGUE & 1) { VM_WAIT(); __syncthreads(); {  p0_prologue(F);  } } } SEAM(PH_PROLOGUE);

    if (IN(PH_INPROJ)) { {
        { pg8::Gemm g{F.XB, F.WIN, D_MODEL, D_MODEL, D_MODEL}; pg8::StaticOrder S; S.init(T, LDP, F.G, (int)blockIdx.x); pg8::EpiStoreBf16 E{F.PROJ, LDP};
          pg8::gemm_phase<pg8::EpiStoreBf16, pg8::StaticOrder, true>(F.lds, g, S, E); }
        { pg8::Gemm g{F.XB, F.WIN + (size_t)PSMALL * D_MODEL, D_MODEL, D_MODEL, KSLAB}; pg8::SplitKOrder S{T / 256, NSLAB, KSLAB, F.G, (int)blockIdx.x}; pg8::EpiSlabF32 E{F.DTF, KSLAB, (size_t)T * 256};
          pg8::gemm_phase<pg8::EpiSlabF32, pg8::SplitKOrder, false>(F.lds, g, S, E); }
     } if (PROBE_MASK >> PH_INPROJ & 1) { VM_WAIT(); __syncthreads(); {
        { pg8::Gemm g{F.XB, F.WIN, D_MODEL, D_MODEL, D_MODEL}; pg8::StaticOrder S; S.init(T, LDP, F.G, (int)blockIdx.x); pg8::EpiStoreBf16 E{F.PROJ, LDP};
          pg8::gemm_phase<pg8::EpiStoreBf16, pg8::StaticOrder, true>(F.lds, g, S, E); }
        { pg8::Gemm g{F.XB, F.WIN + (size_t)PSMALL * D_MODEL, D_MODEL, D_MODEL, KSLAB}; pg8::SplitKOrder S{T / 256, NSLAB, KSLAB, F.G, (int)blockIdx.x}; pg8::EpiSlabF32 E{F.DTF, KSLAB, (size_t)T * 256};
          pg8::gemm_phase<pg8::EpiSlabF32, pg8::SplitKOrder, false>(F.lds, g, S, E); }
     } } } SEAM(PH_INPROJ);

    if (IN(PH_PREP)) { {  p2_prep(F);  } if (PROBE_MASK >> PH_PREP & 1) { VM_WAIT(); __syncthreads(); {  p2_prep(F);  } } } SEAM(PH_PREP);

    if (IN(PH_SSD)) { {  ssd::phase((ssd::lptr)F.lds, F.PROJ, F.XACT, F.DTV, F.a_log, F.ssd_d, F.AM, F.SSQ, F.G, (int)blockIdx.x);  } if (PROBE_MASK >> PH_SSD & 1) { VM_WAIT(); __syncthreads(); {  ssd::phase((ssd::lptr)F.lds, F.PROJ, F.XACT, F.DTV, F.a_log, F.ssd_d, F.AM, F.SSQ, F.G, (int)blockIdx.x);  } } } SEAM(PH_SSD);
    if (IN(PH_ATTN)) { {  fox::phase((fox::lptr)F.lds, F.PROJ, F.LC, F.CT, F.AM, F.G, (int)blockIdx.x);  } if (PROBE_MASK >> PH_ATTN & 1) { VM_WAIT(); __syncthreads(); {  fox::phase((fox::lptr)F.lds, F.PROJ, F.LC, F.CT, F.AM, F.G, (int)blockIdx.x);  } } } SEAM(PH_ATTN);

    if (IN(PH_NORM)) { {  p5_norm(F);  } if (PROBE_MASK >> PH_NORM & 1) { VM_WAIT(); __syncthreads(); {  p5_norm(F);  } } } SEAM(PH_NORM);

    if (IN(PH_MERGE1)) { {  pg8::Gemm g{F.AM, F.WP, KM, KM, D_INNER}; pg8::StaticOrder S; S.init(T, D_MODEL, F.G, (int)blockIdx.x); pg8::EpiGate1 E{F.PROJ, F.gate_bias, F.M1};
        pg8::gemm_phase<pg8::EpiGate1, pg8::StaticOrder, true>(F.lds, g, S, E);  } if (PROBE_MASK >> PH_MERGE1 & 1) { VM_WAIT(); __syncthreads(); {  pg8::Gemm g{F.AM, F.WP, KM, KM, D_INNER}; pg8::StaticOrder S; S.init(T, D_MODEL, F.G, (int)blockIdx.x); pg8::EpiGate1 E{F.PROJ, F.gate_bias, F.M1};
        pg8::gemm_phase<pg8::EpiGate1, pg8::StaticOrder, true>(F.lds, g, S, E);  } } } SEAM(PH_MERGE1);

    if (IN(PH_MERGE2)) { {  pg8::Gemm g{F.AM + D_INNER, F.WP + D_INNER, KM, KM, D_ATT}; pg8::StaticOrder S; S.init(T, D_MODEL, F.G, (int)blockIdx.x); pg8::EpiGate2 E{F.PROJ, F.gate_bias + D_MODEL, F.M1, F.MG};
        pg8::gemm_phase<pg8::EpiGate2, pg8::StaticOrder, true>(F.lds, g, S, E);  } if (PROBE_MASK >> PH_MERGE2 & 1) { VM_WAIT(); __syncthreads(); {  pg8::Gemm g{F.AM + D_INNER, F.WP + D_INNER, KM, KM, D_ATT}; pg8::StaticOrder S; S.init(T, D_MODEL, F.G, (int)blockIdx.x); pg8::EpiGate2 E{F.PROJ, F.gate_bias + D_MODEL, F.M1, F.MG};
        pg8::gemm_phase<pg8::EpiGate2, pg8::StaticOrder, true>(F.lds, g, S, E);  } } } SEAM(PH_MERGE2);

    if (IN(PH_MIX)) { {  pg8::Gemm g{F.MG, F.WO, D_MODEL, D_MODEL, D_MODEL}; pg8::StaticOrder S; S.init(T, D_MODEL, F.G, (int)blockIdx.x); pg8::EpiResid E{F.x, F.M1};
        pg8::gemm_phase<pg8::EpiResid, pg8::StaticOrder, true>(F.lds, g, S, E);  } if (PROBE_MASK >> PH_MIX & 1) { VM_WAIT(); __syncthreads(); {  pg8::Gemm g{F.MG, F.WO, D_MODEL, D_MODEL, D_MODEL}; pg8::StaticOrder S; S.init(T, D_MODEL, F.G, (int)blockIdx.x); pg8::EpiResid E{F.x, F.M1};
        pg8::gemm_phase<pg8::EpiResid, pg8::StaticOrder, true>(F.lds, g, S, E);  } } } SEAM(PH_MIX);

    if (IN(PH_LN1)) { {  ln_rows<true>(F, F.M1, F.ln1_g, F.ln1_b, F.H1, F.H1B);  } if (PROBE_MASK >> PH_LN1 & 1) { VM_WAIT(); __syncthreads(); {  ln_rows<true>(F, F.M1, F.ln1_g, F.ln1_b, F.H1, F.H1B);  } } } SEAM(PH_LN1);

    if (IN(PH_UP)) { {  pg8::Gemm g{F.H1B, F.WUP, D_MODEL, D_MODEL, D_MODEL}; pg8::StaticOrder S; S.init(T, 2 * D_FF, F.G, (int)blockIdx.x); pg8::EpiStoreBf16 E{F.U, 2 * D_FF};
        pg8::gemm_phase<pg8::EpiStoreBf16, pg8::StaticOrder, true>(F.lds, g, S, E);  } if (PROBE_MASK >> PH_UP & 1) { VM_WAIT(); __syncthreads(); {  pg8::Gemm g{F.H1B, F.WUP, D_MODEL, D_MODEL, D_MODEL}; pg8::StaticOrder S; S.init(T, 2 * D_FF, F.G, (int)blockIdx.x); pg8::EpiStoreBf16 E{F.U, 2 * D_FF};
        pg8::gemm_phase<pg8::EpiStoreBf16, pg8::StaticOrder, true>(F.lds, g, S, E);  } } } SEAM(PH_UP);

    if (IN(PH_ACT)) { {  constexpr int N_ACT = (T / 16) * 43; for (int it = F.gw; it < N_ACT; it += F.ngw) p11_act_item(F, it);  } if (PROBE_MASK >> PH_ACT & 1) { VM_WAIT(); __syncthreads(); {  constexpr int N_ACT = (T / 16) * 43; for (int it = F.gw; it < N_ACT; it += F.ngw) p11_act_item(F, it);  } } } SEAM(PH_ACT);

    if (IN(PH_DOWN)) { {  pg8::Gemm g{F.ACT, F.WD, D_FF, D_FF, D_FF}; pg8::StaticOrder S; S.init(T, D_MODEL, F.G, (int)blockIdx.x); pg8::EpiResid E{F.H1, F.M1};
        pg8::gemm_phase<pg8::EpiResid, pg8::StaticOrder, true>(F.lds, g, S, E);  } if (PROBE_MASK >> PH_DOWN & 1) { VM_WAIT(); __syncthreads(); {  pg8::Gemm g{F.ACT, F.WD, D_FF, D_FF, D_FF}; pg8::StaticOrder S; S.init(T, D_MODEL, F.G, (int)blockIdx.x); pg8::EpiResid E{F.H1, F.M1};
        pg8::gemm_phase<pg8::EpiResid, pg8::StaticOrder, true>(F.lds, g, S, E);  } } } SEAM(PH_DOWN);

    if (IN(PH_LN2)) { {  ln_rows<false>(F, F.M1, F.ln2_g, F.ln2_b, F.out, nullptr);  } if (PROBE_MASK >> PH_LN2 & 1) { VM_WAIT(); __syncthreads(); {  ln_rows<false>(F, F.M1, F.ln2_g, F.ln2_b, F.out, nullptr);  } } }
#undef IN
#undef SEAM
}

extern "C" void kernel_launch(void* const* d_in, const int* in_sizes, int n_in, void* d_out, int out_size, void* d_ws, size_t ws_size, hipStream_t stream) {
    static int grid = 0;
    if (grid == 0) {
        if (n_in != 21 || in_sizes[0] != T * D_MODEL || out_size != T * D_MODEL || ws_size < WS_END) { fprintf(stderr, "kernel_launch: unexpected shapes (n_in %d, in0 %d, out %d, ws %zu < %zu); nothing launched\n", n_in, n_in > 0 ? in_sizes[0] : -1, out_size, ws_size, (size_t)WS_END); grid = -1; return; }
        int dev = 0, cus = 0, per_cu = 0;
        if (hipGetDevice(&dev) != hipSuccess || hipDeviceGetAttribute(&cus, hipDeviceAttributeMultiprocessorCount, dev) != hipSuccess) { grid = -1; return; }
        if (hipFuncSetAttribute((const void*)mk_fwd, hipFuncAttributeMaxDynamicSharedMemorySize, LDS_BYTES) != hipSuccess) { fprintf(stderr, "kernel_launch: hipFuncSetAttribute failed\n"); grid = -1; return; }
        if (hipOccupancyMaxActiveBlocksPerMultiprocessor(&per_cu, (const void*)mk_fwd, NWAVES * 64, LDS_BYTES) != hipSuccess || per_cu < 1) fprintf(stderr, "kernel_launch: note: occupancy query reports %d workgroups per CU\n", per_cu);
        (void)hipGetLastError();
        grid = cus;
    }
    if (grid < 0) return;
    (void)hipMemsetAsync((char*)d_ws + WS_CTL, 0, CTL_ZERO_BYTES, stream);
    Params p{};
    for (int i = 0; i < 21; ++i) p.in[i] = (const float*)d_in[i];
    p.out = (float*)d_out; p.ws = (unsigned char*)d_ws;
#if MK_ONE_LAUNCH
    p.ph_lo = 0; p.ph_hi = PH_COUNT;
    hipLaunchKernelGGL(mk_fwd, dim3(grid), dim3(NWAVES * 64), LDS_BYTES, stream, p);
#else
    for (int ph = 0; ph < PH_COUNT; ++ph) {
        p.ph_lo = ph; p.ph_hi = ph + 1;
        hipLaunchKernelGGL(mk_fwd, dim3(grid), dim3(NWAVES * 64), LDS_BYTES, stream, p);
    }
#endif
}
```

Measured before the change: 6.367 ms.

## Fuse grouped RMSNorm and both merge GEMMs into one K=12288 GEMM with in-loop scaling

Removes the separate normalisation pass over the concatenated SSD/attention activations and the two merge GEMMs with an fp32 intermediate. It replaces them with a single GEMM over K=12288. A hook rescales the accumulator after each 16-tile K segment using per-row ratios of RMS factors held in LDS. After the SSD part it folds the SSD gate times the inverse of the attention gate into the accumulator, so the epilogue applies only the attention sigmoid. This saves a full read-modify-write of the activation buffer and the M1 round trip, at the cost of extra accumulator multiplies, more reliance on fp32 precision (gate ratios via exp could overflow), and removal of probe duplication paths.

```diff
diff --git a/kernel.hip b/kernel.hip
--- a/kernel.hip
+++ b/kernel.hip
@@ -47,10 +47,11 @@
 __device__ __forceinline__ float bf_lo(unsigned w) { return __uint_as_float(w << 16); }
 __device__ __forceinline__ float bf_hi(unsigned w) { return __uint_as_float(w & 0xffff0000u); }
 __device__ __forceinline__ float bf2f(bf16 b) { return __uint_as_float(((unsigned)b) << 16); }
-__device__ __forceinline__ float silu_f(float x) { return x / (1.f + __expf(-x)); }
-__device__ __forceinline__ float sigmoid_f(float x) { return 1.f / (1.f + __expf(-x)); }
+__device__ __forceinline__ float silu_f(float x) { return x * __builtin_amdgcn_rcpf(1.f + __expf(-x)); }
+__device__ __forceinline__ float sigmoid_f(float x) { return __builtin_amdgcn_rcpf(1.f + __expf(-x)); }
 __device__ __forceinline__ float softplus_f(float x) { return x > 20.f ? x : log1pf(__expf(x)); }
 __device__ __forceinline__ float logsigmoid_f(float x) { return fminf(x, 0.f) - log1pf(__expf(-fabsf(x))); }
+__device__ __forceinline__ void unpack8(const u32x4 w, float (&v)[8]) { v[0] = bf_lo(w.x); v[1] = bf_hi(w.x); v[2] = bf_lo(w.y); v[3] = bf_hi(w.y); v[4] = bf_lo(w.z); v[5] = bf_hi(w.z); v[6] = bf_lo(w.w); v[7] = bf_hi(w.w); }
 
 namespace pg8 {
 constexpr int BM = 256, BK = 64, HALF = 128, HTB = HALF * BK * 2, STAGE_BYTES = 8 * HTB, NXCD = 8, WGM = 8;
@@ -58,24 +59,27 @@
 __host__ __device__ __forceinline__ void stage_rc(int b, int& R, int& C) { const int st = b / 1024, sb = b % 1024, swz = sb ^ (((sb >> 9) & 1) << 5); R = (st >> 1) * 16 + swz / 64; C = (st & 1) * 32 + (swz % 64) / 2; }
 __host__ __device__ __forceinline__ int perm32(int rho) { const int n = rho >> 4, i = rho & 15; return 8 * (i >> 2) + 4 * n + (i & 3); }
 
-struct Unit { int pm, pn, ka; };
+struct Unit { int pm, pn, ka, nkt; };
 struct Gemm { const bf16* A; const bf16* Bt; int lda, ldb, K; };
 
 struct StaticOrder {
-    int nM, nN, nwg, G, c;
-    __host__ __device__ void init(int M, int N, int G_, int c_) { nM = M / BM; nN = N / BM; nwg = nM * nN; G = G_; c = c_; }
+    int nM, nN, nwg, G, c, nkt;
+    __host__ __device__ void init(int M, int N, int G_, int c_, int K_) { nM = M / BM; nN = N / BM; nwg = nM * nN; G = G_; c = c_; nkt = K_ / BK; }
     __host__ __device__ bool next(int i, Unit& u) const {
         const long L = (long)i * G + c; if (L >= nwg) return false;
         int wgid = (int)L; { const int q = nwg / NXCD, r = nwg % NXCD, xcd = wgid % NXCD, off = wgid / NXCD; wgid = (xcd < r ? xcd * (q + 1) : r * (q + 1) + (xcd - r) * q) + off; }
         const int nig = WGM * nN, gid = wgid / nig, fm = gid * WGM, gsz = (nM - fm) < WGM ? (nM - fm) : WGM;
-        u.pm = fm + ((wgid % nig) % gsz); u.pn = (wgid % nig) / gsz; u.ka = 0; return true;
+        u.pm = fm + ((wgid % nig) % gsz); u.pn = (wgid % nig) / gsz; u.ka = 0; u.nkt = nkt; return true;
     }
     __device__ __forceinline__ void a_ready(const Unit&) const {}
     __device__ __forceinline__ void done(const Unit&) const {}
 };
+struct MergeOrder : StaticOrder {
+    __host__ __device__ bool next(int i, Unit& u) const { const bool ok = StaticOrder::next(i >> 1, u); if (i & 1) { u.ka = D_INNER; u.nkt = D_ATT / BK; } else { u.ka = 0; u.nkt = D_INNER / BK; } return ok; }
+};
 struct SplitKOrder {
     int nM, nS, kslab, G, c;
-    __host__ __device__ bool next(int i, Unit& u) const { const long L = (long)i * G + c; if (L >= (long)nM * nS) return false; u.pm = (int)(L % nM); u.pn = 0; u.ka = (int)(L / nM) * kslab; return true; }
+    __host__ __device__ bool next(int i, Unit& u) const { const long L = (long)i * G + c; if (L >= (long)nM * nS) return false; u.pm = (int)(L % nM); u.pn = 0; u.ka = (int)(L / nM) * kslab; u.nkt = kslab / BK; return true; }
     __device__ __forceinline__ void a_ready(const Unit&) const {}
     __device__ __forceinline__ void done(const Unit&) const {}
 };
@@ -111,48 +115,63 @@
                     for (int n = 0; n < 2; ++n) *(f32x4*)(rowp + bj * HALF + n * 16) = acc[ai][bj][m][n]; }
     }
 };
-struct EpiGate1 {
-    static constexpr bool PERM = false;
-    const bf16* proj; const float* gb; float* M1;
+struct MergeHook {
+    static constexpr bool ON = true; static constexpr int SEG = 16;
+    LAS float* tab; const float* RT; const bf16* proj; const float* gb;
+    __device__ __forceinline__ void unit_start(const Unit& u) const {
+        int tid = threadIdx.x; asm volatile("" : "+v"(tid)); const int row = tid >> 1, half = tid & 1;
+        const f32x4 v = *(const f32x4*)(RT + (size_t)(u.pm * BM + row) * 8 + half * 4);
+        *(LAS f32x4*)(tab + row * 8 + half * 4) = v;
+    }
+    __device__ __forceinline__ void after(int te, f32x4 (&acc)[2][2][4][2], const Unit& u, int wr, int wc, int fr, int fq) const {
+        if (te > D_INNER / BK) return;
+        const int g = (te >> 4) - 1;
+        asm volatile("" : "+v"(fr), "+v"(fq));
+#pragma unroll
+        for (int ai = 0; ai < 2; ++ai)
+#pragma unroll
+            for (int m = 0; m < 4; ++m) { const float f = tab[(ai * HALF + wr * 64 + m * 16 + fr) * 8 + g];
+#pragma unroll
+                for (int bj = 0; bj < 2; ++bj)
+#pragma unroll
+                    for (int n = 0; n < 2; ++n) acc[ai][bj][m][n] *= f; }
+        if (g == 7) {
+            const int row0 = u.pm * BM + wr * 64 + fr, col0 = u.pn * BM + wc * 32 + 8 * fq;
+#pragma unroll
+            for (int bj = 0; bj < 2; ++bj) { const int c = col0 + bj * HALF;
+                const f32x4 s0 = *(const f32x4*)(gb + c), s1 = *(const f32x4*)(gb + c + 4), a0 = *(const f32x4*)(gb + D_MODEL + c), a1 = *(const f32x4*)(gb + D_MODEL + c + 4);
+#pragma unroll
+                for (int ai = 0; ai < 2; ++ai) {
+                    u32x4 gs[4], ga[4];
+#pragma unroll
+                    for (int m = 0; m < 4; ++m) { const size_t r = (size_t)(row0 + ai * HALF + m * 16); gs[m] = *(const u32x4*)(proj + r * LDP + PGS + c); ga[m] = *(const u32x4*)(proj + r * LDP + PGA + c); }
+#pragma unroll
+                    for (int m = 0; m < 4; ++m) { float vs[8], va[8]; unpack8(gs[m], vs); unpack8(ga[m], va);
+#pragma unroll
+                        for (int e = 0; e < 4; ++e) {
+                            acc[ai][bj][m][0][e] *= (1.f + __expf(-(va[e] + a0[e]))) * __builtin_amdgcn_rcpf(1.f + __expf(-(vs[e] + s0[e])));
+                            acc[ai][bj][m][1][e] *= (1.f + __expf(-(va[4 + e] + a1[e]))) * __builtin_amdgcn_rcpf(1.f + __expf(-(vs[4 + e] + s1[e]))); } }
+                    asm volatile("" ::: "memory");
+                } }
+        }
+    }
+};
+struct EpiMerge {
+    static constexpr bool PERM = true;
+    const bf16* proj; const float* gb; bf16* MG;
     __device__ __forceinline__ void operator()(const f32x4 (&acc)[2][2][4][2], const Unit& u, int wr, int wc, int fr, int fq) const {
-        const int row0 = u.pm * BM + wr * 64 + fr, col0 = u.pn * BM + wc * 32 + 4 * fq;
-        f32x4 bv[2][2];
-#pragma unroll
-        for (int bj = 0; bj < 2; ++bj)
-#pragma unroll
-            for (int n = 0; n < 2; ++n) bv[bj][n] = *(const f32x4*)(gb + col0 + bj * HALF + n * 16);
-#pragma unroll
-        for (int ai = 0; ai < 2; ++ai)
-#pragma unroll
-            for (int m = 0; m < 4; ++m) { const size_t r = (size_t)(row0 + ai * HALF + m * 16);
-#pragma unroll
-                for (int bj = 0; bj < 2; ++bj)
-#pragma unroll
-                    for (int n = 0; n < 2; ++n) { const int c = col0 + bj * HALF + n * 16; const u32x2 g = *(const u32x2*)(proj + r * LDP + PGS + c);
-                        f32x4 o; o[0] = sigmoid_f(bf_lo(g.x) + bv[bj][n][0]) * acc[ai][bj][m][n][0]; o[1] = sigmoid_f(bf_hi(g.x) + bv[bj][n][1]) * acc[ai][bj][m][n][1];
-                        o[2] = sigmoid_f(bf_lo(g.y) + bv[bj][n][2]) * acc[ai][bj][m][n][2]; o[3] = sigmoid_f(bf_hi(g.y) + bv[bj][n][3]) * acc[ai][bj][m][n][3];
-                        *(f32x4*)(M1 + r * D_MODEL + c) = o; } }
-    }
-};
-struct EpiGate2 {
-    static constexpr bool PERM = true;
-    const bf16* proj; const float* gb; const float* M1; bf16* MG;
-    __device__ __forceinline__ void operator()(const f32x4 (&acc)[2][2][4][2], const Unit& u, int wr, int wc, int fr, int fq) const {
-        const int row0 = u.pm * BM + wr * 64 + fr, col0 = u.pn * BM + wc * 32 + 8 * fq;
-#pragma unroll
-        for (int ai = 0; ai < 2; ++ai)
-#pragma unroll
-            for (int m = 0; m < 4; ++m) { const size_t r = (size_t)(row0 + ai * HALF + m * 16);
-#pragma unroll
-                for (int bj = 0; bj < 2; ++bj) { const int c = col0 + bj * HALF;
-                    const u32x4 g = *(const u32x4*)(proj + r * LDP + PGA + c); const f32x4 b0 = *(const f32x4*)(gb + c), b1 = *(const f32x4*)(gb + c + 4);
-                    const f32x4 p0 = *(const f32x4*)(M1 + r * D_MODEL + c), p1 = *(const f32x4*)(M1 + r * D_MODEL + c + 4);
+        int row0 = u.pm * BM + wr * 64 + fr, col0 = u.pn * BM + wc * 32 + 8 * fq;
+        asm volatile("" : "+v"(row0), "+v"(col0));
+#pragma unroll
+        for (int bj = 0; bj < 2; ++bj) { const int c = col0 + bj * HALF; const f32x4 b0 = *(const f32x4*)(gb + c), b1 = *(const f32x4*)(gb + c + 4);
+#pragma unroll
+            for (int ai = 0; ai < 2; ++ai)
+#pragma unroll
+                for (int m = 0; m < 4; ++m) { const size_t r = (size_t)(row0 + ai * HALF + m * 16);
+                    const u32x4 ga = *(const u32x4*)(proj + r * LDP + PGA + c); float va[8]; unpack8(ga, va);
                     const f32x4 v0 = acc[ai][bj][m][0], v1 = acc[ai][bj][m][1];
-                    const float o0 = p0[0] + sigmoid_f(bf_lo(g.x) + b0[0]) * v0[0], o1 = p0[1] + sigmoid_f(bf_hi(g.x) + b0[1]) * v0[1];
-                    const float o2 = p0[2] + sigmoid_f(bf_lo(g.y) + b0[2]) * v0[2], o3 = p0[3] + sigmoid_f(bf_hi(g.y) + b0[3]) * v0[3];
-                    const float o4 = p1[0] + sigmoid_f(bf_lo(g.z) + b1[0]) * v1[0], o5 = p1[1] + sigmoid_f(bf_hi(g.z) + b1[1]) * v1[1];
-                    const float o6 = p1[2] + sigmoid_f(bf_lo(g.w) + b1[2]) * v1[2], o7 = p1[3] + sigmoid_f(bf_hi(g.w) + b1[3]) * v1[3];
-                    u32x4 w; w.x = cvt_pk_bf16(o0, o1); w.y = cvt_pk_bf16(o2, o3); w.z = cvt_pk_bf16(o4, o5); w.w = cvt_pk_bf16(o6, o7);
+                    u32x4 w; w.x = cvt_pk_bf16(v0[0] * sigmoid_f(va[0] + b0[0]), v0[1] * sigmoid_f(va[1] + b0[1])); w.y = cvt_pk_bf16(v0[2] * sigmoid_f(va[2] + b0[2]), v0[3] * sigmoid_f(va[3] + b0[3]));
+                    w.z = cvt_pk_bf16(v1[0] * sigmoid_f(va[4] + b1[0]), v1[1] * sigmoid_f(va[5] + b1[1])); w.w = cvt_pk_bf16(v1[2] * sigmoid_f(va[6] + b1[2]), v1[3] * sigmoid_f(va[7] + b1[3]));
                     *(u32x4*)(MG + r * D_MODEL + c) = w; } }
     }
 };
@@ -160,7 +179,8 @@
     static constexpr bool PERM = false;
     const float* base; float* out;
     __device__ __forceinline__ void operator()(const f32x4 (&acc)[2][2][4][2], const Unit& u, int wr, int wc, int fr, int fq) const {
-        const int row0 = u.pm * BM + wr * 64 + fr, col0 = u.pn * BM + wc * 32 + 4 * fq;
+        int row0 = u.pm * BM + wr * 64 + fr, col0 = u.pn * BM + wc * 32 + 4 * fq;
+        asm volatile("" : "+v"(row0), "+v"(col0));
 #pragma unroll
         for (int ai = 0; ai < 2; ++ai)
 #pragma unroll
@@ -172,10 +192,12 @@
     }
 };
 
-template <class Epi, class Sched, bool ALIGN_EPI>
-__device__ __forceinline__ void gemm_phase(LAS unsigned char* lds, const Gemm g, const Sched& S, const Epi& E) {
+struct NoHook { static constexpr bool ON = false; static constexpr int SEG = 0;
+    __device__ __forceinline__ void unit_start(const Unit&) const {}
+    __device__ __forceinline__ void after(int, f32x4 (&)[2][2][4][2], const Unit&, int, int, int, int) const {} };
+template <class Epi, class Sched, bool ALIGN_EPI, class Hook = NoHook>
+__device__ __forceinline__ void gemm_phase(LAS unsigned char* lds, const Gemm g, const Sched& S, const Epi& E, const Hook& H = Hook()) {
     const int tid = threadIdx.x, wid = __builtin_amdgcn_readfirstlane(tid >> 6), lane = tid & 63, wr = wid >> 2, wc = wid & 3, fr = lane & 15, fq = lane >> 4;
-    const int nt = g.K / BK;
     unsigned voffA[2], voffB[2];
 #pragma unroll
     for (int i = 0; i < 2; ++i) { int R, C; stage_rc(tid * 16 + i * 8192, R, C); const int Rb = Epi::PERM ? ((R & ~31) + perm32(R & 31)) : R;
@@ -210,6 +232,7 @@
     bf16x8 At[4][2], B0[2][2], B1[2][2];
     const char* cA = (const char*)g.A + (size_t)cur.pm * 2 * hA + (size_t)cur.ka * 2; const char* cB = (const char*)g.Bt + (size_t)cur.pn * 2 * hB + (size_t)cur.ka * 2;
     S.a_ready(cur);
+    if constexpr (Hook::ON) H.unit_start(cur);
     PG8_STAGE(PG8_SB(0, 0), cB, voffB); PG8_STAGE(PG8_SB(0, 1), cB + hB, voffB); PG8_STAGE(PG8_SA(0, 0), cA, voffA); PG8_STAGE(PG8_SA(0, 1), cA + hA, voffA);
     if (wr == 1) PG8_BAR;
     PG8_WAIT_V(2); PG8_BAR;
@@ -218,7 +241,10 @@
     for (;;) {
         const bool has_next = S.next(ui + 1, nxt);
         const char* nA = has_next ? (const char*)g.A + (size_t)nxt.pm * 2 * hA + (size_t)nxt.ka * 2 : cA; const char* nB = has_next ? (const char*)g.Bt + (size_t)nxt.pn * 2 * hB + (size_t)nxt.ka * 2 : cB;
-        for (int t = 0; t < nt; t += 2) {
+        const int nt = cur.nkt;
+        for (int tb = 0; tb < nt; tb += (Hook::ON ? Hook::SEG : nt)) {
+        const int te = Hook::ON ? tb + Hook::SEG : nt;
+        for (int t = tb; t < te; t += 2) {
             const bool last = (t == nt - 2);
             const char* a1 = cA + (size_t)(t + 1) * kstep;
             const char* a2 = last ? nA : cA + (size_t)(t + 2) * kstep; const char* b2 = last ? nB : cB + (size_t)(t + 2) * kstep;
@@ -233,9 +259,12 @@
             PG8_LDA(At, 1, 1); PG8_STAGE(PG8_SB(1, 0), b3, voffB); PG8_STAGE(PG8_SB(1, 1), b3 + hB, voffB); PG8_STAGE(PG8_SA(1, 0), a3, voffA);
             PG8_WAIT_V(8); PG8_WAIT_L(0); PG8_BAR; PG8_MMA(1, 0, At, B0); PG8_MMA(1, 1, At, B1); PG8_BAR; PG8_SCHED;
         }
+        if constexpr (Hook::ON) H.after(te, acc, cur, wr, wc, fr, fq);
+        }
         if constexpr (ALIGN_EPI) { if (wr == 0) PG8_BAR; }
         E(acc, cur, wr, wc, fr, fq); S.done(cur);
         if (!has_next) break;
+        if constexpr (Hook::ON) H.unit_start(nxt);
 #pragma unroll
         for (int a = 0; a < 2; ++a)
 #pragma unroll
@@ -334,7 +363,7 @@
     const float *x, *w_in, *conv_w, *conv_b, *dt_bias, *a_log, *ssd_d, *norm_w, *f_bias, *gate_bias, *w_pssd, *w_patt, *w_out, *ln1_g, *ln1_b, *w_up, *fconv_w, *fconv_b, *w_down, *ln2_g, *ln2_b;
     float* out;
     bf16 *XB, *WIN, *WP, *WO, *WUP, *WD, *PROJ, *XACT, *AM, *MG, *H1B, *U, *ACT;
-    float *DTF, *DTV, *LC, *CT, *SSQ, *M1, *H1;
+    float *DTF, *DTV, *LC, *CT, *SSQ, *RT, *M1, *H1;
 };
 
 __device__ __forceinline__ void transpose_item(const float* __restrict__ W, int N, int k0, int n0, bf16* dst, int ldt, const float* kscale, LAS float* scr, int lane) {
@@ -376,7 +405,6 @@
         u32x4 w; w.x = cvt_pk_bf16(a[0], a[1]); w.y = cvt_pk_bf16(a[2], a[3]); w.z = cvt_pk_bf16(b[0], b[1]); w.w = cvt_pk_bf16(b[2], b[3]); *(u32x4*)(F.XB + i * 8) = w; }
 }
 
-__device__ __forceinline__ void unpack8(const u32x4 w, float (&v)[8]) { v[0] = bf_lo(w.x); v[1] = bf_hi(w.x); v[2] = bf_lo(w.y); v[3] = bf_hi(w.y); v[4] = bf_lo(w.z); v[5] = bf_hi(w.z); v[6] = bf_lo(w.w); v[7] = bf_hi(w.w); }
 __device__ __forceinline__ void p2_conv_item(Frame& F, int item) {
     const int tb = item / 20, cb = item % 20, t0 = tb * 16, c0 = cb * 512 + F.lane * 8;
     const bool first = (t0 & (SEQ - 1)) == 0;
@@ -435,22 +463,15 @@
     }
 }
 
-__device__ __forceinline__ void p5_norm(Frame& F) {
+__device__ __forceinline__ void rt_rows(Frame& F) {
     for (int t = F.gw; t < T; t += F.ngw) {
         const f32x4 q = *(const f32x4*)(F.SSQ + (size_t)t * 256 + F.lane * 4);
         float s0 = (q[0] + q[1]) + (q[2] + q[3]);
 #pragma unroll
         for (int o = 1; o < 8; o <<= 1) s0 += __shfl_xor(s0, o);
-        const float r0 = rsqrtf(s0 * (1.f / 1024.f) + RMS_EPS);
-        bf16* row = F.AM + (size_t)t * KM + F.lane * 8;
-        u32x4 rw[16];
-#pragma unroll
-        for (int j = 0; j < 16; ++j) rw[j] = *(const u32x4*)(row + j * 512);
-#pragma unroll
-        for (int j = 0; j < 16; ++j) { const int g = j >> 1; const float r = __shfl(r0, g * 8);
-            u32x4 w = rw[j]; float v[8]; unpack8(w, v);
-            w.x = cvt_pk_bf16(v[0] * r, v[1] * r); w.y = cvt_pk_bf16(v[2] * r, v[3] * r); w.z = cvt_pk_bf16(v[4] * r, v[5] * r); w.w = cvt_pk_bf16(v[6] * r, v[7] * r);
-            *(u32x4*)(row + j * 512) = w; }
+        const float r = rsqrtf(s0 * (1.f / 1024.f) + RMS_EPS);
+        const float rn = __shfl(r, (F.lane + 8) & 63);
+        if ((F.lane & 7) == 0) F.RT[(size_t)t * 8 + (F.lane >> 3)] = (F.lane < 56) ? r / rn : r;
     }
 }
 
@@ -549,6 +570,10 @@
         f32x16 st = {};
         Pre P;
         loads(P, XACT, DTV, row0, h, g, tid, wid, lane);
+        u32x2 zn[4];
+        if (wid < 4) { const bf16* zp = PROJ + (row0 + 32 * (wid & 1) + r32) * LDP + PZ + h * SSD_P + 32 * (wid >> 1) + 4 * hi;
+#pragma unroll
+            for (int q = 0; q < 4; ++q) zn[q] = *(const u32x2*)(zp + 8 * q); }
         for (int c = 0; c < SEQ / 64; ++c) {
             const size_t t0 = row0 + (size_t)c * 64;
             { const int rowA = tid >> 4, ch = tid & 15;
@@ -569,10 +594,12 @@
             if (c + 1 < SEQ / 64) loads(P, XACT, DTV, t0 + 64, h, g, tid, wid, lane);
             if (wid < 4) {
                 const int lt = wid & 1, pt2 = wid >> 1;
-                const bf16* zp = PROJ + (t0 + 32 * lt + r32) * LDP + PZ + h * SSD_P + 32 * pt2 + 4 * hi;
                 u32x2 zr[4];
 #pragma unroll
-                for (int q = 0; q < 4; ++q) zr[q] = *(const u32x2*)(zp + 8 * q);
+                for (int q = 0; q < 4; ++q) zr[q] = zn[q];
+                if (c + 1 < SEQ / 64) { const bf16* zp = PROJ + (t0 + 64 + 32 * lt + r32) * LDP + PZ + h * SSD_P + 32 * pt2 + 4 * hi;
+#pragma unroll
+                    for (int q = 0; q < 4; ++q) zn[q] = *(const u32x2*)(zp + 8 * q); }
                 const float acsl = vec[V_ACS / 4 + 32 * lt + r32];
                 bf16x8 gf[2][2];
                 const lptr cmrow = lds + O_CM + (32 * lt + r32) * PCM + hi * 16;
@@ -862,7 +889,9 @@
 #undef SBAR
 }
 
-enum { PH_PROLOGUE = 0, PH_INPROJ, PH_PREP, PH_SSD, PH_ATTN, PH_NORM, PH_MERGE1, PH_MERGE2, PH_MIX, PH_LN1, PH_UP, PH_ACT, PH_DOWN, PH_LN2, PH_COUNT };
+enum { PH_PROLOGUE = 0, PH_INPROJ, PH_PREP, PH_SSD, PH_ATTN, PH_MERGE, PH_MIX, PH_LN1, PH_UP, PH_ACT, PH_DOWN, PH_LN2, PH_COUNT };
+constexpr int TAB_OFF = RING_BYTES + 1024;
+static_assert(TAB_OFF + 8192 <= LDS_BYTES && MISC_OFF + 128 <= TAB_OFF, "LDS map");
 
 __global__ void __launch_bounds__(NWAVES * 64, 2) mk_fwd(Params p) {
     extern __shared__ __attribute__((aligned(16))) unsigned char lds_raw[];
@@ -877,7 +906,7 @@
     unsigned char* ws = p.ws;
     F.XB = (bf16*)(ws + WS_XB); F.WIN = (bf16*)(ws + WS_WIN); F.WP = (bf16*)(ws + WS_WP); F.WO = (bf16*)(ws + WS_WO); F.WUP = (bf16*)(ws + WS_WUP); F.WD = (bf16*)(ws + WS_WD);
     F.PROJ = (bf16*)(ws + WS_PROJ); F.XACT = (bf16*)(ws + WS_XACT); F.AM = (bf16*)(ws + WS_AM); F.MG = (bf16*)(ws + WS_MG); F.H1B = (bf16*)(ws + WS_H1B); F.U = (bf16*)(ws + WS_U); F.ACT = (bf16*)(ws + WS_ACT);
-    F.DTF = (float*)(ws + WS_DTF); F.DTV = (float*)(ws + WS_DTV); F.LC = (float*)(ws + WS_LC); F.CT = (float*)(ws + WS_CT); F.SSQ = (float*)(ws + WS_SSQ); F.M1 = (float*)(ws + WS_M1); F.H1 = (float*)(ws + WS_H1);
+    F.DTF = (float*)(ws + WS_DTF); F.DTV = (float*)(ws + WS_DTV); F.LC = (float*)(ws + WS_LC); F.CT = (float*)(ws + WS_CT); F.SSQ = (float*)(ws + WS_SSQ); F.RT = (float*)(ws + WS_CT + 512 * 1024); F.M1 = (float*)(ws + WS_M1); F.H1 = (float*)(ws + WS_H1);
     for (int u = F.tid; u < (LDS_BYTES - RING_BYTES) / 4; u += NWAVES * 64) ((LAS unsigned*)(F.lds + RING_BYTES))[u] = 0u;
     __syncthreads();
     const int lo = p.ph_lo, hi = p.ph_hi;
@@ -886,52 +915,39 @@
 #define IN(k) (lo <= (k) && (k) < hi)
 #define SEAM(k) do { if (IN(k) && IN((k) + 1)) xcd_barrier(bar); } while (0)
 
-    if (IN(PH_PROLOGUE)) { {  p0_prologue(F);  } if (PROBE_MASK >> PH_PROLOGUE & 1) { VM_WAIT(); __syncthreads(); {  p0_prologue(F);  } } } SEAM(PH_PROLOGUE);
-
-    if (IN(PH_INPROJ)) { {
-        { pg8::Gemm g{F.XB, F.WIN, D_MODEL, D_MODEL, D_MODEL}; pg8::StaticOrder S; S.init(T, LDP, F.G, (int)blockIdx.x); pg8::EpiStoreBf16 E{F.PROJ, LDP};
+    if (IN(PH_PROLOGUE)) { p0_prologue(F); } SEAM(PH_PROLOGUE);
+
+    if (IN(PH_INPROJ)) {
+        { pg8::Gemm g{F.XB, F.WIN, D_MODEL, D_MODEL, D_MODEL}; pg8::StaticOrder S; S.init(T, LDP, F.G, (int)blockIdx.x, D_MODEL); pg8::EpiStoreBf16 E{F.PROJ, LDP};
           pg8::gemm_phase<pg8::EpiStoreBf16, pg8::StaticOrder, true>(F.lds, g, S, E); }
         { pg8::Gemm g{F.XB, F.WIN + (size_t)PSMALL * D_MODEL, D_MODEL, D_MODEL, KSLAB}; pg8::SplitKOrder S{T / 256, NSLAB, KSLAB, F.G, (int)blockIdx.x}; pg8::EpiSlabF32 E{F.DTF, KSLAB, (size_t)T * 256};
           pg8::gemm_phase<pg8::EpiSlabF32, pg8::SplitKOrder, false>(F.lds, g, S, E); }
-     } if (PROBE_MASK >> PH_INPROJ & 1) { VM_WAIT(); __syncthreads(); {
-        { pg8::Gemm g{F.XB, F.WIN, D_MODEL, D_MODEL, D_MODEL}; pg8::StaticOrder S; S.init(T, LDP, F.G, (int)blockIdx.x); pg8::EpiStoreBf16 E{F.PROJ, LDP};
-          pg8::gemm_phase<pg8::EpiStoreBf16, pg8::StaticOrder, true>(F.lds, g, S, E); }
-        { pg8::Gemm g{F.XB, F.WIN + (size_t)PSMALL * D_MODEL, D_MODEL, D_MODEL, KSLAB}; pg8::SplitKOrder S{T / 256, NSLAB, KSLAB, F.G, (int)blockIdx.x}; pg8::EpiSlabF32 E{F.DTF, KSLAB, (size_t)T * 256};
-          pg8::gemm_phase<pg8::EpiSlabF32, pg8::SplitKOrder, false>(F.lds, g, S, E); }
-     } } } SEAM(PH_INPROJ);
-
-    if (IN(PH_PREP)) { {  p2_prep(F);  } if (PROBE_MASK >> PH_PREP & 1) { VM_WAIT(); __syncthreads(); {  p2_prep(F);  } } } SEAM(PH_PREP);
-
-    if (IN(PH_SSD)) { {  ssd::phase((ssd::lptr)F.lds, F.PROJ, F.XACT, F.DTV, F.a_log, F.ssd_d, F.AM, F.SSQ, F.G, (int)blockIdx.x);  } if (PROBE_MASK >> PH_SSD & 1) { VM_WAIT(); __syncthreads(); {  ssd::phase((ssd::lptr)F.lds, F.PROJ, F.XACT, F.DTV, F.a_log, F.ssd_d, F.AM, F.SSQ, F.G, (int)blockIdx.x);  } } } SEAM(PH_SSD);
-    if (IN(PH_ATTN)) { {  fox::phase((fox::lptr)F.lds, F.PROJ, F.LC, F.CT, F.AM, F.G, (int)blockIdx.x);  } if (PROBE_MASK >> PH_ATTN & 1) { VM_WAIT(); __syncthreads(); {  fox::phase((fox::lptr)F.lds, F.PROJ, F.LC, F.CT, F.AM, F.G, (int)blockIdx.x);  } } } SEAM(PH_ATTN);
-
-    if (IN(PH_NORM)) { {  p5_norm(F);  } if (PROBE_MASK >> PH_NORM & 1) { VM_WAIT(); __syncthreads(); {  p5_norm(F);  } } } SEAM(PH_NORM);
-
-    if (IN(PH_MERGE1)) { {  pg8::Gemm g{F.AM, F.WP, KM, KM, D_INNER}; pg8::StaticOrder S; S.init(T, D_MODEL, F.G, (int)blockIdx.x); pg8::EpiGate1 E{F.PROJ, F.gate_bias, F.M1};
-        pg8::gemm_phase<pg8::EpiGate1, pg8::StaticOrder, true>(F.lds, g, S, E);  } if (PROBE_MASK >> PH_MERGE1 & 1) { VM_WAIT(); __syncthreads(); {  pg8::Gemm g{F.AM, F.WP, KM, KM, D_INNER}; pg8::StaticOrder S; S.init(T, D_MODEL, F.G, (int)blockIdx.x); pg8::EpiGate1 E{F.PROJ, F.gate_bias, F.M1};
-        pg8::gemm_phase<pg8::EpiGate1, pg8::StaticOrder, true>(F.lds, g, S, E);  } } } SEAM(PH_MERGE1);
-
-    if (IN(PH_MERGE2)) { {  pg8::Gemm g{F.AM + D_INNER, F.WP + D_INNER, KM, KM, D_ATT}; pg8::StaticOrder S; S.init(T, D_MODEL, F.G, (int)blockIdx.x); pg8::EpiGate2 E{F.PROJ, F.gate_bias + D_MODEL, F.M1, F.MG};
-        pg8::gemm_phase<pg8::EpiGate2, pg8::StaticOrder, true>(F.lds, g, S, E);  } if (PROBE_MASK >> PH_MERGE2 & 1) { VM_WAIT(); __syncthreads(); {  pg8::Gemm g{F.AM + D_INNER, F.WP + D_INNER, KM, KM, D_ATT}; pg8::StaticOrder S; S.init(T, D_MODEL, F.G, (int)blockIdx.x); pg8::EpiGate2 E{F.PROJ, F.gate_bias + D_MODEL, F.M1, F.MG};
-        pg8::gemm_phase<pg8::EpiGate2, pg8::StaticOrder, true>(F.lds, g, S, E);  } } } SEAM(PH_MERGE2);
-
-    if (IN(PH_MIX)) { {  pg8::Gemm g{F.MG, F.WO, D_MODEL, D_MODEL, D_MODEL}; pg8::StaticOrder S; S.init(T, D_MODEL, F.G, (int)blockIdx.x); pg8::EpiResid E{F.x, F.M1};
-        pg8::gemm_phase<pg8::EpiResid, pg8::StaticOrder, true>(F.lds, g, S, E);  } if (PROBE_MASK >> PH_MIX & 1) { VM_WAIT(); __syncthreads(); {  pg8::Gemm g{F.MG, F.WO, D_MODEL, D_MODEL, D_MODEL}; pg8::StaticOrder S; S.init(T, D_MODEL, F.G, (int)blockIdx.x); pg8::EpiResid E{F.x, F.M1};
-        pg8::gemm_phase<pg8::EpiResid, pg8::StaticOrder, true>(F.lds, g, S, E);  } } } SEAM(PH_MIX);
-
-    if (IN(PH_LN1)) { {  ln_rows<true>(F, F.M1, F.ln1_g, F.ln1_b, F.H1, F.H1B);  } if (PROBE_MASK >> PH_LN1 & 1) { VM_WAIT(); __syncthreads(); {  ln_rows<true>(F, F.M1, F.ln1_g, F.ln1_b, F.H1, F.H1B);  } } } SEAM(PH_LN1);
-
-    if (IN(PH_UP)) { {  pg8::Gemm g{F.H1B, F.WUP, D_MODEL, D_MODEL, D_MODEL}; pg8::StaticOrder S; S.init(T, 2 * D_FF, F.G, (int)blockIdx.x); pg8::EpiStoreBf16 E{F.U, 2 * D_FF};
-        pg8::gemm_phase<pg8::EpiStoreBf16, pg8::StaticOrder, true>(F.lds, g, S, E);  } if (PROBE_MASK >> PH_UP & 1) { VM_WAIT(); __syncthreads(); {  pg8::Gemm g{F.H1B, F.WUP, D_MODEL, D_MODEL, D_MODEL}; pg8::StaticOrder S; S.init(T, 2 * D_FF, F.G, (int)blockIdx.x); pg8::EpiStoreBf16 E{F.U, 2 * D_FF};
-        pg8::gemm_phase<pg8::EpiStoreBf16, pg8::StaticOrder, true>(F.lds, g, S, E);  } } } SEAM(PH_UP);
-
-    if (IN(PH_ACT)) { {  constexpr int N_ACT = (T / 16) * 43; for (int it = F.gw; it < N_ACT; it += F.ngw) p11_act_item(F, it);  } if (PROBE_MASK >> PH_ACT & 1) { VM_WAIT(); __syncthreads(); {  constexpr int N_ACT = (T / 16) * 43; for (int it = F.gw; it < N_ACT; it += F.ngw) p11_act_item(F, it);  } } } SEAM(PH_ACT);
-
-    if (IN(PH_DOWN)) { {  pg8::Gemm g{F.ACT, F.WD, D_FF, D_FF, D_FF}; pg8::StaticOrder S; S.init(T, D_MODEL, F.G, (int)blockIdx.x); pg8::EpiResid E{F.H1, F.M1};
-        pg8::gemm_phase<pg8::EpiResid, pg8::StaticOrder, true>(F.lds, g, S, E);  } if (PROBE_MASK >> PH_DOWN & 1) { VM_WAIT(); __syncthreads(); {  pg8::Gemm g{F.ACT, F.WD, D_FF, D_FF, D_FF}; pg8::StaticOrder S; S.init(T, D_MODEL, F.G, (int)blockIdx.x); pg8::EpiResid E{F.H1, F.M1};
-        pg8::gemm_phase<pg8::EpiResid, pg8::StaticOrder, true>(F.lds, g, S, E);  } } } SEAM(PH_DOWN);
-
-    if (IN(PH_LN2)) { {  ln_rows<false>(F, F.M1, F.ln2_g, F.ln2_b, F.out, nullptr);  } if (PROBE_MASK >> PH_LN2 & 1) { VM_WAIT(); __syncthreads(); {  ln_rows<false>(F, F.M1, F.ln2_g, F.ln2_b, F.out, nullptr);  } } }
+    } SEAM(PH_INPROJ);
+
+    if (IN(PH_PREP)) { p2_prep(F); } SEAM(PH_PREP);
+
+    if (IN(PH_SSD)) { ssd::phase((ssd::lptr)F.lds, F.PROJ, F.XACT, F.DTV, F.a_log, F.ssd_d, F.AM, F.SSQ, F.G, (int)blockIdx.x); } SEAM(PH_SSD);
+
+    if (IN(PH_ATTN)) { rt_rows(F); fox::phase((fox::lptr)F.lds, F.PROJ, F.LC, F.CT, F.AM, F.G, (int)blockIdx.x); } SEAM(PH_ATTN);
+
+    if (IN(PH_MERGE)) { pg8::Gemm g{F.AM, F.WP, KM, KM, KM}; pg8::StaticOrder S; S.init(T, D_MODEL, F.G, (int)blockIdx.x, KM);
+        pg8::EpiMerge E{F.PROJ, F.gate_bias + D_MODEL, F.MG}; pg8::MergeHook H{(LAS float*)(F.lds + TAB_OFF), F.RT, F.PROJ, F.gate_bias};
+        pg8::gemm_phase<pg8::EpiMerge, pg8::StaticOrder, true, pg8::MergeHook>(F.lds, g, S, E, H); } SEAM(PH_MERGE);
+
+    if (IN(PH_MIX)) { pg8::Gemm g{F.MG, F.WO, D_MODEL, D_MODEL, D_MODEL}; pg8::StaticOrder S; S.init(T, D_MODEL, F.G, (int)blockIdx.x, D_MODEL); pg8::EpiResid E{F.x, F.M1};
+        pg8::gemm_phase<pg8::EpiResid, pg8::StaticOrder, true>(F.lds, g, S, E); } SEAM(PH_MIX);
+
+    if (IN(PH_LN1)) { ln_rows<true>(F, F.M1, F.ln1_g, F.ln1_b, F.H1, F.H1B); } SEAM(PH_LN1);
+
+    if (IN(PH_UP)) { pg8::Gemm g{F.H1B, F.WUP, D_MODEL, D_MODEL, D_MODEL}; pg8::StaticOrder S; S.init(T, 2 * D_FF, F.G, (int)blockIdx.x, D_MODEL); pg8::EpiStoreBf16 E{F.U, 2 * D_FF};
+        pg8::gemm_phase<pg8::EpiStoreBf16, pg8::StaticOrder, true>(F.lds, g, S, E); } SEAM(PH_UP);
+
+    if (IN(PH_ACT)) { constexpr int N_ACT = (T / 16) * 43; for (int it = F.gw; it < N_ACT; it += F.ngw) p11_act_item(F, it); } SEAM(PH_ACT);
+
+    if (IN(PH_DOWN)) { pg8::Gemm g{F.ACT, F.WD, D_FF, D_FF, D_FF}; pg8::StaticOrder S; S.init(T, D_MODEL, F.G, (int)blockIdx.x, D_FF); pg8::EpiResid E{F.H1, F.M1};
+        pg8::gemm_phase<pg8::EpiResid, pg8::StaticOrder, true>(F.lds, g, S, E); } SEAM(PH_DOWN);
+
+    if (IN(PH_LN2)) { ln_rows<false>(F, F.M1, F.ln2_g, F.ln2_b, F.out, nullptr); }
 #undef IN
 #undef SEAM
 }
```

After: 6.230 ms. 2.1% less time.
